# Kernel optimization log

Hardware: AMD Instinct MI355X
Metric: run time of the kernel (lower is better)

## Reference

```python
"""Two layers of a hybrid diffusion / flow-matching backbone over latent tokens.

Inputs:  x (BATCH, SEQ, D_MODEL) noisy latent tokens on a flattened grid of width GRID_W
         (row = t // GRID_W, column = t % GRID_W); c (BATCH, D_MODEL) conditioning vector;
         ctx (BATCH, CTX_LEN, D_MODEL) context tokens; c_ctx (D_MODEL,) learned modulation
         vector for context tokens; per-layer weights stacked along a leading DEPTH axis.
Output:  latent stream (BATCH, SEQ, D_MODEL).

Each layer: adaLN-modulated pre-RMSNorm -> one combined input projection -> three parallel
mixers (multi-scale centred pooling, differential attention, grouped-query attention), each
multiplied by its own SiLU gate path -> per-branch projection to D_MODEL merged with per-channel
sigmoid gates -> output projection -> adaLN-gated residual. Context tokens use the same weights,
are modulated by c_ctx and read only context; latent tokens read all context + all latent.
"""
import math
import jax
import jax.numpy as jnp
from jax import lax

D_MODEL = 1024
BATCH = 4
SEQ = 8192
DEPTH = 2

GRID_W = 64
CTX_LEN = 256
POOL_GROUPS = 4
POOL_GROUP_DIM = 128
POOL_WIDTH = POOL_GROUPS * POOL_GROUP_DIM
POOL_WINDOWS = (2, 4, 8, 16)
DIFF_HEADS = 4
DIFF_HEAD_DIM = 64
DIFF_WIDTH = DIFF_HEADS * 2 * DIFF_HEAD_DIM
GQA_HEADS = 8
GQA_KV_HEADS = 2
GQA_HEAD_DIM = 64
GQA_GROUP = GQA_HEADS // GQA_KV_HEADS
GQA_WIDTH = GQA_HEADS * GQA_HEAD_DIM
GQA_KV_WIDTH = GQA_KV_HEADS * GQA_HEAD_DIM
N_BRANCHES = 3
BRANCH_WIDTH = 512
IN_SPLITS = (POOL_WIDTH, POOL_WIDTH, DIFF_WIDTH, DIFF_WIDTH, DIFF_WIDTH, DIFF_WIDTH,
             GQA_WIDTH, GQA_KV_WIDTH, GQA_KV_WIDTH, GQA_WIDTH, N_BRANCHES * D_MODEL)
IN_WIDTH = 2 * POOL_WIDTH + 4 * DIFF_WIDTH + 2 * GQA_WIDTH + 2 * GQA_KV_WIDTH + N_BRANCHES * D_MODEL
ROPE_AXIS_DIM = 32
ROPE_BASE = 10000.0
Q_BLOCK = 128
NORM_EPS = 1e-6


def _rmsnorm(x, g):
    x32 = x.astype(jnp.float32)
    y = x32 * lax.rsqrt(jnp.mean(x32 * x32, axis=-1, keepdims=True) + NORM_EPS)
    return (y * g.astype(jnp.float32)).astype(x.dtype)


def _rope_tables(n):
    rows = n // GRID_W
    row = jnp.repeat(jnp.arange(rows, dtype=jnp.float32), GRID_W)
    col = jnp.tile(jnp.arange(GRID_W, dtype=jnp.float32), rows)
    inv = jnp.power(ROPE_BASE, -jnp.arange(0, ROPE_AXIS_DIM, 2, dtype=jnp.float32) / ROPE_AXIS_DIM)
    ang_r = row[:, None] * inv[None, :]
    ang_c = col[:, None] * inv[None, :]
    return (jnp.cos(ang_r), jnp.sin(ang_r), jnp.cos(ang_c), jnp.sin(ang_c))


def _rotate(x, cos, sin):
    m = x.shape[-1] // 2
    x1 = x[..., :m].astype(jnp.float32)
    x2 = x[..., m:].astype(jnp.float32)
    cos = cos[:, None, :]
    sin = sin[:, None, :]
    return jnp.concatenate([x1 * cos - x2 * sin, x1 * sin + x2 * cos], axis=-1).astype(x.dtype)


def _rope_2d(x, tables):
    cr, sr, cc, sc = tables
    return jnp.concatenate([_rotate(x[..., :ROPE_AXIS_DIM], cr, sr),
                            _rotate(x[..., ROPE_AXIS_DIM:], cc, sc)], axis=-1)


def _split_proj(p):
    out = []
    o = 0
    for w in IN_SPLITS:
        out.append(p[..., o:o + w])
        o += w
    return out


def _centred_mean_minus_self(u, window):
    n = u.shape[1]
    left = window // 2
    right = window - 1 - left
    u32 = u.astype(jnp.float32)
    cs = jnp.pad(jnp.cumsum(u32, axis=1), ((0, 0), (1, 0), (0, 0)))
    t = jnp.arange(n)
    hi = jnp.minimum(t + right + 1, n)
    lo = jnp.maximum(t - left, 0)
    s = jnp.take(cs, hi, axis=1) - jnp.take(cs, lo, axis=1)
    cnt = (hi - lo).astype(jnp.float32)[None, :, None]
    return (s / cnt - u32).astype(u.dtype)


def _pool_mixer(u, pool_w, pool_scale):
    b, n, _ = u.shape
    ug = u.reshape(b, n, POOL_GROUPS, POOL_GROUP_DIM)
    pooled = jnp.stack([_centred_mean_minus_self(ug[:, :, g], w) for g, w in enumerate(POOL_WINDOWS)], axis=2)
    mixed = jnp.einsum('bngc,gcd->bngd', pooled, pool_w).reshape(b, n, POOL_WIDTH)
    return mixed * pool_scale


def _heads(pieces, diff_q_norm, diff_k_norm, gqa_q_norm, gqa_k_norm, tables):
    b, n, _ = pieces[0].shape

    def prep(t, nh, g):
        t = _rmsnorm(t.reshape(b, n, nh, -1), g)
        return t if tables is None else _rope_2d(t, tables)

    dq = prep(pieces[2], 2 * DIFF_HEADS, diff_q_norm).reshape(b, n, DIFF_HEADS, 2, DIFF_HEAD_DIM)
    dk = prep(pieces[3], 2 * DIFF_HEADS, diff_k_norm).reshape(b, n, DIFF_HEADS, 2, DIFF_HEAD_DIM)
    dv = pieces[4].reshape(b, n, DIFF_HEADS, 2 * DIFF_HEAD_DIM)
    gq = prep(pieces[6], GQA_HEADS, gqa_q_norm).reshape(b, n, GQA_KV_HEADS, GQA_GROUP, GQA_HEAD_DIM)
    gk = prep(pieces[7], GQA_KV_HEADS, gqa_k_norm)
    gv = pieces[8].reshape(b, n, GQA_KV_HEADS, GQA_HEAD_DIM)
    return dq, dk, dv, gq, gk, gv


def _diff_core(q, k, v, lam):
    s = jnp.einsum('bqhcd,bkhcd->bhcqk', q, k).astype(jnp.float32) * (DIFF_HEAD_DIM ** -0.5)
    p = jax.nn.softmax(s, axis=-1)
    a = (p[:, :, 0] - lam * p[:, :, 1]).astype(v.dtype)
    return jnp.einsum('bhqk,bkhe->bqhe', a, v)


def _diff_post(o, diff_subln, lam_init):
    o = _rmsnorm(o, diff_subln) * (1.0 - lam_init)
    return o.reshape(o.shape[:2] + (DIFF_WIDTH,))


def _gqa_core(q, k, v):
    s = jnp.einsum('bqgrd,bkgd->bgrqk', q, k).astype(jnp.float32) * (GQA_HEAD_DIM ** -0.5)
    p = jax.nn.softmax(s, axis=-1).astype(v.dtype)
    return jnp.einsum('bgrqk,bkgd->bqgrd', p, v)


def _query_blocks(q):
    b, n = q.shape[:2]
    q = q.reshape((b, n // Q_BLOCK, Q_BLOCK) + q.shape[2:])
    return jnp.moveaxis(q, 1, 0)


def _merge_blocks(o):
    o = jnp.moveaxis(o, 0, 1)
    return o.reshape((o.shape[0], o.shape[1] * o.shape[2]) + o.shape[3:])


def _merge(pieces, pool_o, diff_o, gqa_o, w_branch, w_out):
    gqa_o = gqa_o.reshape(gqa_o.shape[:2] + (GQA_WIDTH,))
    b0 = pool_o * jax.nn.silu(pieces[1])
    b1 = diff_o * jax.nn.silu(pieces[5])
    b2 = gqa_o * jax.nn.silu(pieces[9])
    g0, g1, g2 = jnp.split(jax.nn.sigmoid(pieces[10]), N_BRANCHES, axis=-1)
    y = g0 * (b0 @ w_branch[0]) + g1 * (b1 @ w_branch[1]) + g2 * (b2 @ w_branch[2])
    return y @ w_out


def _layer(x, xc, c_act, cc_act, rope, lam_init, ctx_out,
           ada_w, ada_b, norm_g, w_in, pool_w, pool_scale,
           diff_q_norm, diff_k_norm, diff_lambda, diff_subln,
           gqa_q_norm, gqa_k_norm, w_branch, w_out):
    shift, scale, gate = jnp.split(c_act @ ada_w + ada_b, 3, axis=-1)
    shift_c, scale_c, gate_c = jnp.split(cc_act @ ada_w + ada_b, 3, axis=-1)
    h = _rmsnorm(x, norm_g) * (1.0 + scale[:, None, :]) + shift[:, None, :]
    hc = _rmsnorm(xc, norm_g) * (1.0 + scale_c) + shift_c
    p = _split_proj(h @ w_in)
    pc = _split_proj(hc @ w_in)
    dq, dk, dv, gq, gk, gv = _heads(p, diff_q_norm, diff_k_norm, gqa_q_norm, gqa_k_norm, rope)
    dqc, dkc, dvc, gqc, gkc, gvc = _heads(pc, diff_q_norm, diff_k_norm, gqa_q_norm, gqa_k_norm, None)
    lam_p = diff_lambda.astype(jnp.float32)
    lam = jnp.exp(jnp.sum(lam_p[0] * lam_p[1])) - jnp.exp(jnp.sum(lam_p[2] * lam_p[3])) + lam_init

    dk_all = jnp.concatenate([dkc, dk], axis=1)
    dv_all = jnp.concatenate([dvc, dv], axis=1)
    gk_all = jnp.concatenate([gkc, gk], axis=1)
    gv_all = jnp.concatenate([gvc, gv], axis=1)
    diff_o = _merge_blocks(lax.map(lambda qb: _diff_core(qb, dk_all, dv_all, lam), _query_blocks(dq)))
    gqa_o = _merge_blocks(lax.map(lambda qb: _gqa_core(qb, gk_all, gv_all), _query_blocks(gq)))
    pool_o = _pool_mixer(p[0], pool_w, pool_scale)
    out = _merge(p, pool_o, _diff_post(diff_o, diff_subln, lam_init), gqa_o, w_branch, w_out)
    x_new = x + gate[:, None, :] * out

    if ctx_out:
        diff_oc = _diff_core(dqc, dkc, dvc, lam)
        gqa_oc = _gqa_core(gqc, gkc, gvc)
        pool_oc = _pool_mixer(pc[0], pool_w, pool_scale)
        out_c = _merge(pc, pool_oc, _diff_post(diff_oc, diff_subln, lam_init), gqa_oc, w_branch, w_out)
        xc = xc + gate_c * out_c
    return x_new, xc


def setup_inputs(seed: int = 0) -> dict:
    key = jax.random.key(seed)
    ks = jax.random.split(key, 18)
    f32 = jnp.float32

    def nrm(k, shape, s):
        return jax.random.normal(k, shape, f32) * s

    def gain(k, shape):
        return 1.0 + 0.02 * jax.random.normal(k, shape, f32)

    return {
        "x": nrm(ks[0], (BATCH, SEQ, D_MODEL), 1.0),
        "c": nrm(ks[1], (BATCH, D_MODEL), 1.0),
        "ctx": nrm(ks[2], (BATCH, CTX_LEN, D_MODEL), 1.0),
        "c_ctx": nrm(ks[3], (D_MODEL,), 1.0),
        "ada_w": nrm(ks[4], (DEPTH, D_MODEL, 3 * D_MODEL), D_MODEL ** -0.5),
        "ada_b": nrm(ks[5], (DEPTH, 3 * D_MODEL), 0.01),
        "norm_g": gain(ks[6], (DEPTH, D_MODEL)),
        "w_in": nrm(ks[7], (DEPTH, D_MODEL, IN_WIDTH), D_MODEL ** -0.5),
        "pool_w": nrm(ks[8], (DEPTH, POOL_GROUPS, POOL_GROUP_DIM, POOL_GROUP_DIM), POOL_GROUP_DIM ** -0.5),
        "pool_scale": gain(ks[9], (DEPTH, POOL_WIDTH)),
        "diff_q_norm": gain(ks[10], (DEPTH, DIFF_HEAD_DIM)),
        "diff_k_norm": gain(ks[11], (DEPTH, DIFF_HEAD_DIM)),
        "diff_lambda": nrm(ks[12], (DEPTH, 4, DIFF_HEAD_DIM), 0.1),
        "diff_subln": gain(ks[13], (DEPTH, 2 * DIFF_HEAD_DIM)),
        "gqa_q_norm": gain(ks[14], (DEPTH, GQA_HEAD_DIM)),
        "gqa_k_norm": gain(ks[15], (DEPTH, GQA_HEAD_DIM)),
        "w_branch": nrm(ks[16], (DEPTH, N_BRANCHES, BRANCH_WIDTH, D_MODEL), BRANCH_WIDTH ** -0.5),
        "w_out": nrm(ks[17], (DEPTH, D_MODEL, D_MODEL), D_MODEL ** -0.5),
    }


def reference(x, c, ctx, c_ctx, ada_w, ada_b, norm_g, w_in, pool_w, pool_scale,
              diff_q_norm, diff_k_norm, diff_lambda, diff_subln, gqa_q_norm, gqa_k_norm,
              w_branch, w_out):
    rope = _rope_tables(x.shape[1])
    c_act = jax.nn.silu(c)
    cc_act = jax.nn.silu(c_ctx)
    xc = ctx
    for l in range(DEPTH):
        lam_init = 0.8 - 0.6 * math.exp(-0.3 * l)
        x, xc = _layer(x, xc, c_act, cc_act, rope, lam_init, l < DEPTH - 1,
                       ada_w[l], ada_b[l], norm_g[l], w_in[l], pool_w[l], pool_scale[l],
                       diff_q_norm[l], diff_k_norm[l], diff_lambda[l], diff_subln[l],
                       gqa_q_norm[l], gqa_k_norm[l], w_branch[l], w_out[l])
    return x
```

## Files before the change

kernel.hip:

```cpp
#include <hip/hip_runtime.h>
#include <hip/hip_cooperative_groups.h>
#include <cstdio>
namespace cg = cooperative_groups;

typedef unsigned short bf16_t;
typedef short bf16x8 __attribute__((ext_vector_type(8)));
typedef float f32x16 __attribute__((ext_vector_type(16)));
typedef float f32x4 __attribute__((ext_vector_type(4)));
typedef float f32x2 __attribute__((ext_vector_type(2)));
typedef unsigned u32x4 __attribute__((ext_vector_type(4)));
typedef unsigned u32x2 __attribute__((ext_vector_type(2)));
typedef __bf16 bf16v2 __attribute__((ext_vector_type(2)));

#define DI __device__ __forceinline__
#define MFMA(a, b, c) __builtin_amdgcn_mfma_f32_32x32x16_bf16((a), (b), (c), 0, 0, 0)

#ifndef MULTI_LAUNCH
#define MULTI_LAUNCH 0
#endif

constexpr int NLAT = 32768, NTOK = 33792, NKEY = 8448;
constexpr int PMW = 3072;
constexpr int C_U = 0, C_ZP = 512, C_DQ = 1024, C_ZD = 1536, C_GQ = 2048, C_ZG = 2560;
constexpr int TROW = 144;
constexpr int TILEB = 128 * TROW;
constexpr int SMEM_BYTES = 4 * TILEB;
constexpr int ABUF = 64 * TROW + 128 * TROW;
constexpr float LOG2E = 1.4426950408889634f;

struct Params {
  const float *x, *c, *ctx, *c_ctx, *ada_w, *ada_b, *norm_g, *w_in, *pool_w, *pool_scale, *dqn, *dkn, *dlam, *dsub, *gqn, *gkn, *w_branch, *w_out;
  float* out;
  float* mod;
  float* consts;
  bf16_t *WinT, *WbT, *WoT, *WpT, *h, *y, *Pm, *DK, *DVt, *GK, *GVt;
  float* xc1;
  float* stash;
  unsigned* gsc;
  unsigned* bar;
};

DI unsigned pack2(float a, float b) { f32x2 v = {a, b}; bf16v2 r = __builtin_convertvector(v, bf16v2); return __builtin_bit_cast(unsigned, r); }
DI bf16_t f2bf(float a) { return (bf16_t)(pack2(a, a) & 0xffffu); }
DI float bf2f(unsigned v) { return __uint_as_float(v << 16); }
DI float bflo(unsigned v) { return __uint_as_float(v << 16); }
DI float bfhi(unsigned v) { return __uint_as_float(v & 0xffff0000u); }
DI float fast_sigmoid(float v) { return __builtin_amdgcn_rcpf(1.f + __expf(-v)); }
DI float fast_silu(float v) { return v * fast_sigmoid(v); }
DI float wave_sum(float v) {
#pragma unroll
  for (int o = 32; o >= 1; o >>= 1) v += __shfl_xor(v, o);
  return v;
}
DI float wave_max(float v) {
#pragma unroll
  for (int o = 32; o >= 1; o >>= 1) v = fmaxf(v, __shfl_xor(v, o));
  return v;
}
DI int get_tid() { int t = threadIdx.x; asm volatile("" : "+v"(t)); return t; }
template <typename T> DI const T* opaque(const T* q) { asm volatile("" : "+s"(q)); return q; }
DI int crow(int reg, int h) { return (reg & 3) + 8 * (reg >> 2) + 4 * h; }

template <bool SWAP>
DI void gemm_kloop(f32x16 (&acc)[2][2], const bf16_t* __restrict__ A, int lda, const bf16_t* __restrict__ Bt, int ldb, int K, char* smem) {
  const int tid = get_tid(), lane = tid & 63, w = tid >> 6, wm = w >> 1, wn = w & 1, r = lane & 31, h = lane >> 5;
  const int srow = tid >> 3, sch = tid & 7;
  const unsigned ago = (unsigned)(srow * lda + sch * 8) * 2u, bgo = (unsigned)(srow * ldb + sch * 8) * 2u;
  const unsigned astep = (unsigned)lda * 64u, bstep = (unsigned)ldb * 64u;
  const char* Ab = (const char*)A; const char* Bb = (const char*)Bt;
  const int soff = srow * TROW + sch * 16;
  u32x4 ra[4], rb[4];
#pragma unroll
  for (int q = 0; q < 4; ++q) {
    ra[q] = *(const u32x4*)(Ab + (ago + q * astep));
    rb[q] = *(const u32x4*)(Bb + (bgo + q * bstep));
  }
#pragma unroll
  for (int q = 0; q < 4; ++q) {
    *(u32x4*)(smem + soff + q * 32 * TROW) = ra[q];
    *(u32x4*)(smem + TILEB + soff + q * 32 * TROW) = rb[q];
  }
  __syncthreads();
  const int nk = K >> 6;
  const int aoff = (64 * wm + r) * TROW + 16 * h;
  const int boff = TILEB + (64 * wn + r) * TROW + 16 * h;
  for (int kt = 0; kt < nk; ++kt) {
    const char* cur = smem + (kt & 1) * (2 * TILEB);
    if (kt + 1 < nk) {
#pragma unroll
      for (int q = 0; q < 4; ++q) {
        ra[q] = *(const u32x4*)(Ab + (ago + q * astep + (unsigned)(kt + 1) * 128u));
        rb[q] = *(const u32x4*)(Bb + (bgo + q * bstep + (unsigned)(kt + 1) * 128u));
      }
    }
#pragma unroll
    for (int t = 0; t < 4; ++t) {
      const bf16x8 a0 = *(const bf16x8*)(cur + aoff + 32 * t);
      const bf16x8 a1 = *(const bf16x8*)(cur + aoff + 32 * TROW + 32 * t);
      const bf16x8 b0 = *(const bf16x8*)(cur + boff + 32 * t);
      const bf16x8 b1 = *(const bf16x8*)(cur + boff + 32 * TROW + 32 * t);
      if (!SWAP) {
        acc[0][0] = MFMA(a0, b0, acc[0][0]); acc[0][1] = MFMA(a0, b1, acc[0][1]);
        acc[1][0] = MFMA(a1, b0, acc[1][0]); acc[1][1] = MFMA(a1, b1, acc[1][1]);
      } else {
        acc[0][0] = MFMA(b0, a0, acc[0][0]); acc[0][1] = MFMA(b1, a0, acc[0][1]);
        acc[1][0] = MFMA(b0, a1, acc[1][0]); acc[1][1] = MFMA(b1, a1, acc[1][1]);
      }
    }
    if (kt + 1 < nk) {
      char* nxt = smem + ((kt + 1) & 1) * (2 * TILEB);
#pragma unroll
      for (int q = 0; q < 4; ++q) {
        *(u32x4*)(nxt + soff + q * 32 * TROW) = ra[q];
        *(u32x4*)(nxt + TILEB + soff + q * 32 * TROW) = rb[q];
      }
    }
    __syncthreads();
  }
}

DI void zero_acc(f32x16 (&acc)[2][2]) {
#pragma unroll
  for (int i = 0; i < 2; ++i)
#pragma unroll
    for (int j = 0; j < 2; ++j)
#pragma unroll
      for (int e = 0; e < 16; ++e) acc[i][j][e] = 0.f;
}

struct TileWalk {
  int MP, wlast, kf, ktot, x, j, nbx;
  DI void init(int MT, int NT) {
    x = blockIdx.x & 7; j = blockIdx.x >> 3; nbx = gridDim.x >> 3;
    MP = MT >> 3; const int NP = (NT + 7) >> 3; wlast = NT - 8 * (NP - 1);
    const int nfullp = (NP - 1) * MP, totp = NP * MP;
    kf = (nfullp - x + 7) >> 3; if (kf < 0) kf = 0;
    ktot = (totp - x + 7) >> 3; if (ktot < 0) ktot = 0;
  }
  DI bool next(int& m, int& n) {
    int k, q;
    if (j < 64 * kf) { k = j >> 6; q = j & 63; }
    else { const int j2 = j - 64 * kf, pw = 8 * wlast; k = kf + j2 / pw; q = j2 % pw; }
    if (k >= ktot) return false;
    const int id = x + 8 * k, np = id / MP, mp = id % MP;
    m = mp * 8 + (q & 7); n = np * 8 + (q >> 3);
    j += nbx;
    return true;
  }
};

DI void transpose_tile(const float* __restrict__ src, int N, bf16_t* __restrict__ dst, int K, int kt, int nt, char* smem) {
  float* t = (float*)smem;
  const int tid = get_tid();
#pragma unroll
  for (int q = 0; q < 4; ++q) {
    const int idx = tid + 256 * q, row = idx >> 4, c4 = idx & 15;
    const f32x4 v = *(const f32x4*)(src + (size_t)(kt * 64 + row) * N + nt * 64 + c4 * 4);
    t[row * 65 + c4 * 4 + 0] = v[0]; t[row * 65 + c4 * 4 + 1] = v[1]; t[row * 65 + c4 * 4 + 2] = v[2]; t[row * 65 + c4 * 4 + 3] = v[3];
  }
  __syncthreads();
#pragma unroll
  for (int q = 0; q < 2; ++q) {
    const int idx = tid + 256 * q, jn = idx >> 3, kc = idx & 7;
    u32x4 o;
#pragma unroll
    for (int e = 0; e < 4; ++e) o[e] = pack2(t[(kc * 8 + 2 * e) * 65 + jn], t[(kc * 8 + 2 * e + 1) * 65 + jn]);
    *(u32x4*)(dst + (size_t)(nt * 64 + jn) * K + kt * 64 + kc * 8) = o;
  }
  __syncthreads();
}

DI void phase0(const Params& p, char* smem) {
  const int tid = get_tid(), lane = tid & 63, w = tid >> 6;
  constexpr int PER_L = 1856 + 384 + 256 + 16;
  constexpr int NTR = 2 * PER_L, NADA = 96;
  for (int u = blockIdx.x; u < NTR + NADA + 1; u += gridDim.x) {
    if (u < NTR) {
      const int l = u / PER_L; int r = u % PER_L;
      if (r < 1856) { transpose_tile(p.w_in + (size_t)l * 1024 * 7424, 7424, p.WinT + (size_t)l * 7424 * 1024, 1024, r / 116, r % 116, smem); }
      else if (r < 2240) { r -= 1856; const int i = r >> 7, r2 = r & 127;
        transpose_tile(p.w_branch + (size_t)(l * 3 + i) * 512 * 1024, 1024, p.WbT + (size_t)(l * 3 + i) * 1024 * 512, 512, r2 >> 4, r2 & 15, smem); }
      else if (r < 2496) { r -= 2240; transpose_tile(p.w_out + (size_t)l * 1024 * 1024, 1024, p.WoT + (size_t)l * 1024 * 1024, 1024, r >> 4, r & 15, smem); }
      else { r -= 2496; const int g = r >> 2;
        transpose_tile(p.pool_w + (size_t)(l * 4 + g) * 128 * 128, 128, p.WpT + (size_t)(l * 4 + g) * 128 * 128, 128, (r >> 1) & 1, r & 1, smem); }
    } else if (u < NTR + NADA) {
      const int a = u - NTR, l = a / 48, n0 = (a % 48) * 64;
      float* s = (float*)smem;
      for (int i = tid; i < 5 * 1024; i += 256) {
        const int rr = i >> 10, k = i & 1023;
        const float v = rr < 4 ? p.c[rr * 1024 + k] : p.c_ctx[k];
        s[i] = v / (1.f + __expf(-v));
      }
      __syncthreads();
      float a5[5] = {0.f, 0.f, 0.f, 0.f, 0.f};
      const float* wp = p.ada_w + (size_t)l * 1024 * 3072 + n0 + lane;
      for (int k = w * 256; k < w * 256 + 256; ++k) {
        const float wv = wp[(size_t)k * 3072];
#pragma unroll
        for (int rr = 0; rr < 5; ++rr) a5[rr] += s[rr * 1024 + k] * wv;
      }
      __syncthreads();
      float* part = (float*)smem + 5 * 1024;
#pragma unroll
      for (int rr = 0; rr < 5; ++rr) part[(w * 5 + rr) * 64 + lane] = a5[rr];
      __syncthreads();
      for (int i = tid; i < 5 * 64; i += 256) {
        const int rr = i >> 6, nn = i & 63;
        const float v = part[(0 * 5 + rr) * 64 + nn] + part[(1 * 5 + rr) * 64 + nn] + part[(2 * 5 + rr) * 64 + nn] + part[(3 * 5 + rr) * 64 + nn];
        p.mod[(l * 5 + rr) * 3072 + n0 + nn] = v + p.ada_b[l * 3072 + n0 + nn];
      }
      __syncthreads();
    } else {
      if (w == 0) {
        for (int l = 0; l < 2; ++l) {
          const float* lp = p.dlam + l * 256;
          const float s1 = wave_sum(lp[lane] * lp[64 + lane]);
          const float s2 = wave_sum(lp[128 + lane] * lp[192 + lane]);
          const float lam_init = 0.8f - 0.6f * expf(-0.3f * (float)l);
          const float lam = expf(s1) - expf(s2) + lam_init;
          const float mdq = wave_max(fabsf(p.dqn[l * 64 + lane])), mdk = wave_max(fabsf(p.dkn[l * 64 + lane]));
          const float mgq = wave_max(fabsf(p.gqn[l * 64 + lane])), mgk = wave_max(fabsf(p.gkn[l * 64 + lane]));
          if (lane == 0) {
            p.consts[l * 4 + 0] = lam;
            p.consts[l * 4 + 1] = -(LOG2E * 8.f * mdq * mdk);
            p.consts[l * 4 + 2] = -(LOG2E * 8.f * mgq * mgk);
            p.consts[l * 4 + 3] = lam_init;
          }
        }
      }
    }
  }
}

DI void phase1(const Params& p, int l) {
  const int tid = get_tid(), lane = tid & 63, w = tid >> 6;
  const float* xlat = l == 0 ? p.x : p.out;
  const float* xctx = l == 0 ? p.ctx : p.xc1;
  const float* g = p.norm_g + l * 1024;
  for (int rb = blockIdx.x * 4; rb < NTOK; rb += gridDim.x * 4) {
    const int row = rb + w;
    const float* src; int mr;
    if (row < NLAT) { src = xlat + (size_t)row * 1024; mr = row >> 13; } else { src = xctx + (size_t)(row - NLAT) * 1024; mr = 4; }
    const float* md = p.mod + (l * 5 + mr) * 3072;
    f32x4 v[4]; float ss = 0.f;
#pragma unroll
    for (int q = 0; q < 4; ++q) { v[q] = *(const f32x4*)(src + q * 256 + lane * 4); ss += v[q][0] * v[q][0] + v[q][1] * v[q][1] + v[q][2] * v[q][2] + v[q][3] * v[q][3]; }
    ss = wave_sum(ss);
    const float rstd = __builtin_amdgcn_rsqf(ss * (1.f / 1024.f) + 1e-6f);
#pragma unroll
    for (int q = 0; q < 4; ++q) {
      const int k = q * 256 + lane * 4;
      const f32x4 gg = *(const f32x4*)(g + k), sh = *(const f32x4*)(md + k), sc = *(const f32x4*)(md + 1024 + k);
      float o[4];
#pragma unroll
      for (int e = 0; e < 4; ++e) o[e] = v[q][e] * rstd * gg[e] * (1.f + sc[e]) + sh[e];
      u32x2 pk = {pack2(o[0], o[1]), pack2(o[2], o[3])};
      *(u32x2*)(p.h + (size_t)row * 1024 + k) = pk;
    }
  }
}

DI void p2_plain(const f32x16 (&acc)[2][2], bf16_t* __restrict__ dst  , bool silu) {
  const int tid = get_tid(), lane = tid & 63, w = tid >> 6, wm = w >> 1, wn = w & 1, r = lane & 31, h = lane >> 5;
#pragma unroll
  for (int i = 0; i < 2; ++i)
#pragma unroll
    for (int j = 0; j < 2; ++j)
#pragma unroll
      for (int e = 0; e < 16; ++e) {
        float v = acc[i][j][e];
        if (silu) v = fast_silu(v);
        dst[(size_t)(64 * wm + 32 * i + crow(e, h)) * PMW + 64 * wn + 32 * j + r] = f2bf(v);
      }
}

DI void p2_qk(const f32x16 (&acc)[2][2], bf16_t* __restrict__ dst, int ldd, const float* __restrict__ gn, bool rope, int t0, float oscale) {
  const int tid = get_tid(), lane = tid & 63, w = tid >> 6, wm = w >> 1, r = lane & 31, h = lane >> 5;
#pragma unroll
  for (int i = 0; i < 2; ++i) {
    const int tok = 64 * wm + 32 * i + r;
    float y[2][16]; float ss = 0.f;
#pragma unroll
    for (int j = 0; j < 2; ++j)
#pragma unroll
      for (int e = 0; e < 16; ++e) { y[j][e] = acc[i][j][e]; ss += y[j][e] * y[j][e]; }
    ss += __shfl_xor(ss, 32);
    const float rstd = __builtin_amdgcn_rsqf(ss * (1.f / 64.f) + 1e-6f);
#pragma unroll
    for (int j = 0; j < 2; ++j)
#pragma unroll
      for (int e = 0; e < 16; ++e) y[j][e] *= rstd * gn[32 * j + crow(e, h)];
    if (rope) {
      const int tseq = t0 + tok;
#pragma unroll
      for (int j = 0; j < 2; ++j) {
        const float pos = (float)(j == 0 ? (tseq >> 6) : (tseq & 63));
#pragma unroll
        for (int e = 0; e < 8; ++e) {
          const float m = (float)crow(e, h);
          const float ang = pos * __builtin_amdgcn_exp2f(m * -0.8304820237218406f);
          const float cs = __cosf(ang), sn = __sinf(ang);
          const float x1 = y[j][e], x2 = y[j][e + 8];
          y[j][e] = x1 * cs - x2 * sn; y[j][e + 8] = x1 * sn + x2 * cs;
        }
      }
    }
    bf16_t* drow = dst + (size_t)tok * ldd;
#pragma unroll
    for (int j = 0; j < 2; ++j)
#pragma unroll
      for (int g4 = 0; g4 < 4; ++g4) {
        u32x2 pk = {pack2(y[j][4 * g4] * oscale, y[j][4 * g4 + 1] * oscale), pack2(y[j][4 * g4 + 2] * oscale, y[j][4 * g4 + 3] * oscale)};
        *(u32x2*)(drow + 32 * j + 8 * g4 + 4 * h) = pk;
      }
  }
}

DI void p2_v(const f32x16 (&acc)[2][2], bf16_t* __restrict__ dst) {
  const int tid = get_tid(), lane = tid & 63, w = tid >> 6, wm = w >> 1, wn = w & 1, r = lane & 31, h = lane >> 5;
#pragma unroll
  for (int i = 0; i < 2; ++i)
#pragma unroll
    for (int j = 0; j < 2; ++j)
#pragma unroll
      for (int e = 0; e < 16; ++e)
        dst[(size_t)(64 * wn + 32 * j + crow(e, h)) * NKEY + 64 * wm + 32 * i + r] = f2bf(acc[i][j][e]);
}

DI void phase2(const Params& p, int l, char* smem) {
  const int w = get_tid() >> 6, wn = w & 1;
  const bf16_t* W = p.WinT + (size_t)l * 7424 * 1024;
  TileWalk tw; tw.init(264, 34);
  int mt, pn;
  while (tw.next(mt, pn)) {
    const int row0 = mt * 128;
    const bool isctx = mt >= 256;
    const int b = isctx ? ((mt - 256) >> 1) : (mt >> 6);
    const int t0 = isctx ? ((mt - 256) & 1) * 128 : (mt & 63) * 128;
    const int key0 = isctx ? t0 : 256 + t0;
    const bf16_t* A = p.h + (size_t)row0 * 1024;
    const bf16_t* Bt = W + (size_t)pn * 128 * 1024;
    f32x16 acc[2][2]; zero_acc(acc);
    const bool plain = pn < 8 || (pn >= 20 && pn < 24) || pn >= 30;
    if (plain) {
      gemm_kloop<false>(acc, A, 1024, Bt, 1024, 1024, smem);
      int pcol; bool silu;
      if (pn < 4) { pcol = pn * 128; silu = false; } else if (pn < 8) { pcol = pn * 128; silu = true; }
      else if (pn < 24) { pcol = pn * 128 - 1024; silu = true; } else { pcol = pn * 128 - 1280; silu = true; }
      p2_plain(acc, p.Pm + (size_t)row0 * PMW + pcol, silu);
    } else {
      gemm_kloop<true>(acc, A, 1024, Bt, 1024, 1024, smem);
      if (pn < 12) {
        p2_qk(acc, p.Pm + (size_t)row0 * PMW + pn * 128 + 64 * wn, PMW, p.dqn + l * 64, !isctx, t0, LOG2E * 0.125f);
      } else if (pn < 16) {
        p2_qk(acc, p.DK + ((size_t)b * NKEY + key0) * 512 + (pn - 12) * 128 + 64 * wn, 512, p.dkn + l * 64, !isctx, t0, 1.f);
      } else if (pn < 20) {
        p2_v(acc, p.DVt + ((size_t)b * 512 + (pn - 16) * 128) * NKEY + key0);
      } else if (pn < 28) {
        p2_qk(acc, p.Pm + (size_t)row0 * PMW + pn * 128 - 1024 + 64 * wn, PMW, p.gqn + l * 64, !isctx, t0, LOG2E * 0.125f);
      } else if (pn == 28) {
        p2_qk(acc, p.GK + ((size_t)b * NKEY + key0) * 128 + 64 * wn, 128, p.gkn + l * 64, !isctx, t0, 1.f);
      } else {
        p2_v(acc, p.GVt + ((size_t)b * 128) * NKEY + key0);
      }
    }
  }
}

template <int DV>
DI void attn_pass(f32x16 (&O)[DV / 32], float& lsum, const bf16x8 (&qf)[4], const bf16_t* __restrict__ Kb, int ldk, const bf16_t* __restrict__ Vt, int nkeys, float negC, char* smem) {
  constexpr int NV = DV / 32;
  const int tid = get_tid(), lane = tid & 63, r = lane & 31, h = lane >> 5;
  const int pr = (r & 19) | ((r & 4) << 1) | ((r & 8) >> 1);
  const int srow = tid >> 3, sch = tid & 7;
  const unsigned kgo = (unsigned)(srow * ldk + sch * 8) * 2u, vgo = (unsigned)(srow * NKEY + sch * 8) * 2u;
  const unsigned kstep = (unsigned)ldk * 64u;
  constexpr unsigned vstep = (unsigned)NKEY * 64u;
  const char* Kc = (const char*)Kb; const char* Vc = (const char*)Vt;
  const int soff = srow * TROW + sch * 16;
  u32x4 rk[2], rv[NV];
#pragma unroll
  for (int q = 0; q < 2; ++q) rk[q] = *(const u32x4*)(Kc + (kgo + q * kstep));
#pragma unroll
  for (int q = 0; q < NV; ++q) rv[q] = *(const u32x4*)(Vc + (vgo + q * vstep));
#pragma unroll
  for (int q = 0; q < 2; ++q) *(u32x4*)(smem + soff + q * 32 * TROW) = rk[q];
#pragma unroll
  for (int q = 0; q < NV; ++q) *(u32x4*)(smem + 64 * TROW + soff + q * 32 * TROW) = rv[q];
  __syncthreads();
#pragma unroll
  for (int bk = 0; bk < NV; ++bk)
#pragma unroll
    for (int e = 0; e < 16; ++e) O[bk][e] = 0.f;
  lsum = 0.f;
  const int koff = pr * TROW + 16 * h;
  const int voff = 64 * TROW + r * TROW + 16 * h;
  const int nt = nkeys >> 6;
  for (int kt = 0; kt < nt; ++kt) {
    const char* cur = smem + (kt & 1) * ABUF;
    if (kt + 1 < nt) {
#pragma unroll
      for (int q = 0; q < 2; ++q) rk[q] = *(const u32x4*)(Kc + (kgo + (unsigned)(2 * (kt + 1) + q) * kstep));
#pragma unroll
      for (int q = 0; q < NV; ++q) rv[q] = *(const u32x4*)(Vc + (vgo + q * vstep + (unsigned)(kt + 1) * 128u));
    }
#pragma unroll 1
    for (int sb = 0; sb < 2; ++sb) {
      f32x16 S;
#pragma unroll
      for (int e = 0; e < 16; ++e) S[e] = negC;
#pragma unroll
      for (int t = 0; t < 4; ++t) {
        const bf16x8 kf = *(const bf16x8*)(cur + koff + 32 * sb * TROW + 32 * t);
        S = MFMA(kf, qf[t], S);
      }
#pragma unroll
      for (int e = 0; e < 16; ++e) { S[e] = __builtin_amdgcn_exp2f(S[e]); lsum += S[e]; }
      bf16x8 pf[2];
#pragma unroll
      for (int s = 0; s < 2; ++s) {
        u32x4 pk = {pack2(S[8 * s], S[8 * s + 1]), pack2(S[8 * s + 2], S[8 * s + 3]), pack2(S[8 * s + 4], S[8 * s + 5]), pack2(S[8 * s + 6], S[8 * s + 7])};
        pf[s] = __builtin_bit_cast(bf16x8, pk);
      }
#pragma unroll
      for (int bk = 0; bk < NV; ++bk)
#pragma unroll
        for (int s = 0; s < 2; ++s) {
          const bf16x8 vf = *(const bf16x8*)(cur + voff + 32 * bk * TROW + 64 * sb + 32 * s);
          O[bk] = MFMA(vf, pf[s], O[bk]);
        }
    }
    if (kt + 1 < nt) {
      char* nxt = smem + ((kt + 1) & 1) * ABUF;
#pragma unroll
      for (int q = 0; q < 2; ++q) *(u32x4*)(nxt + soff + q * 32 * TROW) = rk[q];
#pragma unroll
      for (int q = 0; q < NV; ++q) *(u32x4*)(nxt + 64 * TROW + soff + q * 32 * TROW) = rv[q];
    }
    __syncthreads();
  }
}

DI void load_q(bf16x8 (&qf)[4], const bf16_t* __restrict__ qp  , int h) {
#pragma unroll
  for (int t = 0; t < 4; ++t) qf[t] = *(const bf16x8*)(qp + 16 * t + 8 * h);
}

DI void diff_unit(const Params& p, int l, int b, int hh, int qrow0, int nkeys, char* smem) {
  const int tid = get_tid(), lane = tid & 63, w = tid >> 6, r = lane & 31, h = lane >> 5;
  const float lam = p.consts[l * 4 + 0], negC = p.consts[l * 4 + 1], lam_init = p.consts[l * 4 + 3];
  const int qrow = qrow0 + 32 * w + r;
  const bf16_t* Vt = p.DVt + ((size_t)b * 512 + hh * 128) * NKEY;
  float* st = p.stash + (size_t)blockIdx.x * 16384 + w * 4096 + lane * 64;
  f32x16 O[4]; float ls; bf16x8 qf[4];
  float sc1 = 0.f;
#pragma unroll 1
  for (int c = 0; c < 2; ++c) {
    load_q(qf, p.Pm + (size_t)qrow * PMW + C_DQ + (2 * hh + c) * 64, h);
    attn_pass<128>(O, ls, qf, p.DK + (size_t)b * NKEY * 512 + (2 * hh + c) * 64, 512, Vt, nkeys, negC, smem);
    ls += __shfl_xor(ls, 32);
    if (c == 0) {
      const float inv = 1.f / ls;
#pragma unroll
      for (int bk = 0; bk < 4; ++bk)
#pragma unroll
        for (int g4 = 0; g4 < 4; ++g4) {
          const f32x4 v4 = {O[bk][4 * g4] * inv, O[bk][4 * g4 + 1] * inv, O[bk][4 * g4 + 2] * inv, O[bk][4 * g4 + 3] * inv};
          *(f32x4*)(st + bk * 16 + g4 * 4) = v4;
        }
    } else sc1 = -lam / ls;
  }
  float ss = 0.f;
#pragma unroll
  for (int bk = 0; bk < 4; ++bk)
#pragma unroll
    for (int g4 = 0; g4 < 4; ++g4) {
      const f32x4 s4 = *(const f32x4*)(st + bk * 16 + g4 * 4);
#pragma unroll
      for (int e = 0; e < 4; ++e) { const float v = s4[e] + sc1 * O[bk][4 * g4 + e]; O[bk][4 * g4 + e] = v; ss += v * v; }
    }
  ss += __shfl_xor(ss, 32);
  const float rs = __builtin_amdgcn_rsqf(ss * (1.f / 128.f) + 1e-6f) * (1.f - lam_init);
  const float* sub = opaque(p.dsub + l * 128);
  bf16_t* zrow = p.Pm + (size_t)qrow * PMW + C_ZD + hh * 128;
#pragma unroll
  for (int bk = 0; bk < 4; ++bk)
#pragma unroll
    for (int g4 = 0; g4 < 4; ++g4) {
      const int dv0 = 32 * bk + 8 * g4 + 4 * h;
      const u32x2 z = *(const u32x2*)(zrow + dv0);
      const f32x4 sg = *(const f32x4*)(sub + dv0);
      const float o0 = O[bk][4 * g4] * rs * sg[0] * bflo(z[0]), o1 = O[bk][4 * g4 + 1] * rs * sg[1] * bfhi(z[0]);
      const float o2 = O[bk][4 * g4 + 2] * rs * sg[2] * bflo(z[1]), o3 = O[bk][4 * g4 + 3] * rs * sg[3] * bfhi(z[1]);
      u32x2 pk = {pack2(o0, o1), pack2(o2, o3)};
      *(u32x2*)(zrow + dv0) = pk;
      asm volatile("" ::: "memory");
    }
}

DI void gqa_unit(const Params& p, int l, int b, int qh, int qrow0, int nkeys, char* smem) {
  const int tid = get_tid(), lane = tid & 63, w = tid >> 6, r = lane & 31, h = lane >> 5;
  const float negC = p.consts[l * 4 + 2];
  const int qrow = qrow0 + 32 * w + r, kvh = qh >> 2;
  f32x16 O[2]; float ls; bf16x8 qf[4];
  load_q(qf, p.Pm + (size_t)qrow * PMW + C_GQ + qh * 64, h);
  attn_pass<64>(O, ls, qf, p.GK + (size_t)b * NKEY * 128 + kvh * 64, 128, p.GVt + ((size_t)b * 128 + kvh * 64) * NKEY, nkeys, negC, smem);
  ls += __shfl_xor(ls, 32);
  const float inv = 1.f / ls;
  bf16_t* zrow = p.Pm + (size_t)qrow * PMW + C_ZG + qh * 64;
#pragma unroll
  for (int bk = 0; bk < 2; ++bk)
#pragma unroll
    for (int g4 = 0; g4 < 4; ++g4) {
      const int dv0 = 32 * bk + 8 * g4 + 4 * h;
      const u32x2 z = *(const u32x2*)(zrow + dv0);
      const float o0 = O[bk][4 * g4] * inv * bflo(z[0]), o1 = O[bk][4 * g4 + 1] * inv * bfhi(z[0]);
      const float o2 = O[bk][4 * g4 + 2] * inv * bflo(z[1]), o3 = O[bk][4 * g4 + 3] * inv * bfhi(z[1]);
      u32x2 pk = {pack2(o0, o1), pack2(o2, o3)};
      *(u32x2*)(zrow + dv0) = pk;
    }
}

DI void pool_unit(const Params& p, int l, int mt, int g, char* smem) {
  const int tid = get_tid(), lane = tid & 63, w = tid >> 6, wm = w >> 1, wn = w & 1, r = lane & 31, h = lane >> 5;
  const int row0 = mt * 128;
  int seq0, n, t0;
  if (mt < 256) { seq0 = (mt >> 6) * 8192; n = 8192; t0 = (mt & 63) * 128; }
  else { const int c = mt - 256; seq0 = NLAT + (c >> 1) * 256; n = 256; t0 = (c & 1) * 128; }
  const int wnd = 2 << g, left = wnd >> 1, right = wnd - 1 - left;
#pragma unroll 1
  for (int q = 0; q < 8; ++q) {
    const int idx = tid + 256 * q, tok = idx >> 4, ch = idx & 15;
    const int t = t0 + tok;
    const int lo = t - left < 0 ? 0 : t - left, hi = t + right + 1 > n ? n : t + right + 1;
    const bf16_t* up = p.Pm + (size_t)seq0 * PMW + C_U + g * 128 + ch * 8;
    float s[8] = {0.f, 0.f, 0.f, 0.f, 0.f, 0.f, 0.f, 0.f};
    for (int tt = lo; tt < hi; ++tt) {
      const u32x4 v = *(const u32x4*)(up + (size_t)tt * PMW);
#pragma unroll
      for (int e = 0; e < 4; ++e) { s[2 * e] += bflo(v[e]); s[2 * e + 1] += bfhi(v[e]); }
    }
    const u32x4 sv = *(const u32x4*)(up + (size_t)t * PMW);
    const float ic = 1.f / (float)(hi - lo);
    u32x4 o;
#pragma unroll
    for (int e = 0; e < 4; ++e) o[e] = pack2(s[2 * e] * ic - bflo(sv[e]), s[2 * e + 1] * ic - bfhi(sv[e]));
    *(u32x4*)(smem + (ch >> 3) * (2 * TILEB) + tok * TROW + (ch & 7) * 16) = o;
    const u32x4 wv = *(const u32x4*)(p.WpT + (size_t)(l * 4 + g) * 128 * 128 + (size_t)tok * 128 + ch * 8);
    *(u32x4*)(smem + (ch >> 3) * (2 * TILEB) + TILEB + tok * TROW + (ch & 7) * 16) = wv;
  }
  __syncthreads();
  f32x16 acc[2][2]; zero_acc(acc);
  const int aoff = (64 * wm + r) * TROW + 16 * h;
  const int boff = TILEB + (64 * wn + r) * TROW + 16 * h;
#pragma unroll
  for (int kt = 0; kt < 2; ++kt) {
    const char* cur = smem + kt * (2 * TILEB);
#pragma unroll
    for (int t = 0; t < 4; ++t) {
      const bf16x8 a0 = *(const bf16x8*)(cur + aoff + 32 * t);
      const bf16x8 a1 = *(const bf16x8*)(cur + aoff + 32 * TROW + 32 * t);
      const bf16x8 b0 = *(const bf16x8*)(cur + boff + 32 * t);
      const bf16x8 b1 = *(const bf16x8*)(cur + boff + 32 * TROW + 32 * t);
      acc[0][0] = MFMA(a0, b0, acc[0][0]); acc[0][1] = MFMA(a0, b1, acc[0][1]);
      acc[1][0] = MFMA(a1, b0, acc[1][0]); acc[1][1] = MFMA(a1, b1, acc[1][1]);
    }
  }
  __syncthreads();
  bf16_t* zp = p.Pm + (size_t)row0 * PMW + C_ZP + g * 128;
  const float* ps = p.pool_scale + l * 512 + g * 128;
#pragma unroll
  for (int i = 0; i < 2; ++i)
#pragma unroll
    for (int j = 0; j < 2; ++j) {
      const int nn = 64 * wn + 32 * j + r;
      const float sc = ps[nn];
#pragma unroll
      for (int e = 0; e < 16; ++e) {
        bf16_t* a = zp + (size_t)(64 * wm + 32 * i + crow(e, h)) * PMW + nn;
        *a = f2bf(acc[i][j][e] * sc * bf2f(*a));
      }
    }
}

DI void phase3(const Params& p, int l, char* smem) {
  const int nCtxD = l == 0 ? 32 : 0, nCtxG = l == 0 ? 64 : 0, nPool = (l == 0 ? 264 : 256) * 4;
  const int e1 = 1024, e2 = e1 + 2048, e3 = e2 + nCtxD, e4 = e3 + nCtxG, e5 = e4 + nPool;
  for (int i = blockIdx.x; i < e5; i += gridDim.x) {
    if (i < e1) {
      const int x = i & 7, j = i >> 3, bh = x + 8 * (j >> 6), qb = j & 63;
      diff_unit(p, l, bh >> 2, bh & 3, (bh >> 2) * 8192 + qb * 128, NKEY, smem);
    } else if (i < e2) {
      const int i2 = i - e1, x = i2 & 7, j = i2 >> 3, b = x >> 1, qh = (x & 1) * 4 + (j >> 6), qb = j & 63;
      gqa_unit(p, l, b, qh, b * 8192 + qb * 128, NKEY, smem);
    } else if (i < e3) {
      const int i3 = i - e2, b = i3 >> 3, hh = (i3 >> 1) & 3, qb = i3 & 1;
      diff_unit(p, l, b, hh, NLAT + b * 256 + qb * 128, 256, smem);
    } else if (i < e4) {
      const int i4 = i - e3, b = i4 >> 4, qh = (i4 >> 1) & 7, qb = i4 & 1;
      gqa_unit(p, l, b, qh, NLAT + b * 256 + qb * 128, 256, smem);
    } else {
      const int i5 = i - e4;
      pool_unit(p, l, i5 >> 2, i5 & 3, smem);
    }
  }
}

DI void phase4(const Params& p, int l, char* smem) {
  const int tid = get_tid(), lane = tid & 63, w = tid >> 6, wm = w >> 1, wn = w & 1, r = lane & 31, h = lane >> 5;
  const bf16_t* W = p.WinT + (size_t)l * 7424 * 1024;
  TileWalk tw; tw.init(l == 0 ? 264 : 256, 8);
  int mt, pn;
  while (tw.next(mt, pn)) {
    const int row0 = mt * 128, n0 = pn * 128;
    unsigned* gs = p.gsc + ((size_t)blockIdx.x * 256 + tid) * 96;
#pragma unroll 1
    for (int i = 0; i < 3; ++i) {
      f32x16 acc[2][2]; zero_acc(acc);
      gemm_kloop<false>(acc, p.h + (size_t)row0 * 1024, 1024, W + (size_t)(4352 + i * 1024 + n0) * 1024, 1024, 1024, smem);
#pragma unroll
      for (int a = 0; a < 2; ++a)
#pragma unroll
        for (int c = 0; c < 2; ++c)
#pragma unroll
          for (int e4 = 0; e4 < 2; ++e4) {
            u32x4 g4v;
#pragma unroll
            for (int e = 0; e < 4; ++e) g4v[e] = pack2(fast_sigmoid(acc[a][c][8 * e4 + 2 * e]), fast_sigmoid(acc[a][c][8 * e4 + 2 * e + 1]));
            *(u32x4*)(gs + i * 32 + (a * 2 + c) * 8 + e4 * 4) = g4v;
          }
    }
    f32x16 yacc[2][2]; zero_acc(yacc);
#pragma unroll 1
    for (int i = 0; i < 3; ++i) {
      f32x16 acc[2][2]; zero_acc(acc);
      const int zc = i == 0 ? C_ZP : (i == 1 ? C_ZD : C_ZG);
      gemm_kloop<false>(acc, p.Pm + (size_t)row0 * PMW + zc, PMW, p.WbT + ((size_t)(l * 3 + i) * 1024 + n0) * 512, 512, 512, smem);
#pragma unroll
      for (int a = 0; a < 2; ++a)
#pragma unroll
        for (int c = 0; c < 2; ++c) {
#pragma unroll
          for (int e4 = 0; e4 < 2; ++e4) {
            const u32x4 g4v = *(const u32x4*)(gs + i * 32 + (a * 2 + c) * 8 + e4 * 4);
#pragma unroll
            for (int e = 0; e < 4; ++e) {
              yacc[a][c][8 * e4 + 2 * e] += bflo(g4v[e]) * acc[a][c][8 * e4 + 2 * e];
              yacc[a][c][8 * e4 + 2 * e + 1] += bfhi(g4v[e]) * acc[a][c][8 * e4 + 2 * e + 1];
            }
          }
          asm volatile("" ::: "memory");
        }
    }
    bf16_t* dst = p.y + (size_t)row0 * 1024 + n0;
#pragma unroll
    for (int a = 0; a < 2; ++a)
#pragma unroll
      for (int c = 0; c < 2; ++c)
#pragma unroll
        for (int e = 0; e < 16; ++e)
          dst[(size_t)(64 * wm + 32 * a + crow(e, h)) * 1024 + 64 * wn + 32 * c + r] = f2bf(yacc[a][c][e]);
  }
}

DI void phase5(const Params& p, int l, char* smem) {
  const int tid = get_tid(), lane = tid & 63, w = tid >> 6, wm = w >> 1, wn = w & 1, r = lane & 31, h = lane >> 5;
  const float* xlat = l == 0 ? p.x : p.out;
  TileWalk tw; tw.init(l == 0 ? 264 : 256, 8);
  int mt, pn;
  while (tw.next(mt, pn)) {
    const int row0 = mt * 128, n0 = pn * 128;
    f32x16 acc[2][2]; zero_acc(acc);
    gemm_kloop<false>(acc, p.y + (size_t)row0 * 1024, 1024, p.WoT + ((size_t)l * 1024 + n0) * 1024, 1024, 1024, smem);
    const bool isctx = mt >= 256;
    const float* src = isctx ? p.ctx + (size_t)(row0 - NLAT) * 1024 : xlat + (size_t)row0 * 1024;
    float* dst = isctx ? p.xc1 + (size_t)(row0 - NLAT) * 1024 : p.out + (size_t)row0 * 1024;
    const float* gate = p.mod + (l * 5 + (isctx ? 4 : (mt >> 6))) * 3072 + 2048 + n0;
#pragma unroll
    for (int a = 0; a < 2; ++a)
#pragma unroll
      for (int c = 0; c < 2; ++c) {
        const int nn = 64 * wn + 32 * c + r;
        const float gt = gate[nn];
#pragma unroll
        for (int e = 0; e < 16; ++e) {
          const size_t o = (size_t)(64 * wm + 32 * a + crow(e, h)) * 1024 + n0 + nn;
          dst[o] = src[o] + gt * acc[a][c][e];
        }
      }
  }
}

DI void grid_barrier(unsigned* ctr, unsigned& target) {
  __syncthreads();
  if (threadIdx.x == 0) {
    target += gridDim.x;
    __builtin_amdgcn_fence(__ATOMIC_RELEASE, "agent");
    asm volatile("s_waitcnt vmcnt(0)" ::: "memory");
    __hip_atomic_fetch_add(ctr, 1u, __ATOMIC_RELAXED, __HIP_MEMORY_SCOPE_AGENT);
    while (__hip_atomic_load(ctr, __ATOMIC_RELAXED, __HIP_MEMORY_SCOPE_AGENT) < target) __builtin_amdgcn_s_sleep(2);
    __builtin_amdgcn_fence(__ATOMIC_ACQUIRE, "agent");
    asm volatile("s_waitcnt vmcnt(0)" ::: "memory");
  }
  __syncthreads();
}

__global__ void __launch_bounds__(256, 2) fwd_kernel(Params p, int ph0, int ph1) {
  __shared__ __attribute__((aligned(16))) char smem[SMEM_BYTES];
  cg::grid_group grid = cg::this_grid();
  unsigned bar_target = 0;
  for (int ph = ph0; ph < ph1; ++ph) {
#ifndef PHMASK
#define PHMASK 63
#endif
    if (ph == 0) { if (PHMASK & 1) phase0(p, smem); }
    else {
      const int l = (ph - 1) / 5, s = (ph - 1) % 5;
      if (s == 0) { if (PHMASK & 2) phase1(p, l); }
      else if (s == 1) { if (PHMASK & 4) phase2(p, l, smem); }
      else if (s == 2) { if (PHMASK & 8) phase3(p, l, smem); }
      else if (s == 3) { if (PHMASK & 16) phase4(p, l, smem); }
      else { if (PHMASK & 32) phase5(p, l, smem); }
    }
    if (ph + 1 < ph1) {
      if (ph1 > 64) grid.sync();
      else grid_barrier(p.bar, bar_target);
    }
  }
}

extern "C" void kernel_launch(void* const* d_in, const int* in_sizes, int n_in, void* d_out, int out_size,
                              void* d_ws, size_t ws_size, hipStream_t stream) {
  static int grid_blocks = 0;
  if (!grid_blocks) {
    int dev = 0, cus = 0, per_cu = 0;
    (void)hipGetDevice(&dev);
    (void)hipDeviceGetAttribute(&cus, hipDeviceAttributeMultiprocessorCount, dev);
    (void)hipOccupancyMaxActiveBlocksPerMultiprocessor(&per_cu, fwd_kernel, 256, 0);
    if (per_cu > 2) per_cu = 2;
    if (per_cu < 1) per_cu = 1;
    grid_blocks = (cus * per_cu) & ~7;
  }
  Params p{};
  p.x = (const float*)d_in[0]; p.c = (const float*)d_in[1]; p.ctx = (const float*)d_in[2]; p.c_ctx = (const float*)d_in[3];
  p.ada_w = (const float*)d_in[4]; p.ada_b = (const float*)d_in[5]; p.norm_g = (const float*)d_in[6]; p.w_in = (const float*)d_in[7];
  p.pool_w = (const float*)d_in[8]; p.pool_scale = (const float*)d_in[9]; p.dqn = (const float*)d_in[10]; p.dkn = (const float*)d_in[11];
  p.dlam = (const float*)d_in[12]; p.dsub = (const float*)d_in[13]; p.gqn = (const float*)d_in[14]; p.gkn = (const float*)d_in[15];
  p.w_branch = (const float*)d_in[16]; p.w_out = (const float*)d_in[17];
  p.out = (float*)d_out;
  char* ws = (char*)d_ws; size_t off = 0;
  auto take = [&](size_t bytes) { char* q = ws + off; off += (bytes + 255) & ~(size_t)255; return q; };
  p.mod = (float*)take(2 * 5 * 3072 * 4);
  p.consts = (float*)take(256);
  p.bar = (unsigned*)take(256);
  p.WinT = (bf16_t*)take((size_t)2 * 7424 * 1024 * 2);
  p.WbT = (bf16_t*)take((size_t)2 * 3 * 1024 * 512 * 2);
  p.WoT = (bf16_t*)take((size_t)2 * 1024 * 1024 * 2);
  p.WpT = (bf16_t*)take((size_t)2 * 4 * 128 * 128 * 2);
  p.h = (bf16_t*)take((size_t)NTOK * 1024 * 2);
  p.y = (bf16_t*)take((size_t)NTOK * 1024 * 2);
  p.Pm = (bf16_t*)take((size_t)NTOK * PMW * 2);
  p.DK = (bf16_t*)take((size_t)4 * NKEY * 512 * 2);
  p.DVt = (bf16_t*)take((size_t)4 * NKEY * 512 * 2);
  p.GK = (bf16_t*)take((size_t)4 * NKEY * 128 * 2);
  p.GVt = (bf16_t*)take((size_t)4 * NKEY * 128 * 2);
  p.xc1 = (float*)take((size_t)1024 * 1024 * 4);
  p.gsc = (unsigned*)p.DK;
  p.stash = (float*)p.y;
  if (off > ws_size) { fprintf(stderr, "workspace too small: need %zu have %zu\n", off, ws_size); return; }
#if MULTI_LAUNCH
  for (int ph = 0; ph < 11; ++ph) hipLaunchKernelGGL(fwd_kernel, dim3(grid_blocks), dim3(256), 0, stream, p, ph, ph + 1);
#else
  (void)hipMemsetAsync(p.bar, 0, 256, stream);
  int ph0 = 0, ph1 = 11;
  void* args[] = {&p, &ph0, &ph1};
  hipError_t e = hipLaunchCooperativeKernel((void*)fwd_kernel, dim3(grid_blocks), dim3(256), args, 0, stream);
  if (e != hipSuccess) fprintf(stderr, "cooperative launch failed: %s (grid %d)\n", hipGetErrorString(e), grid_blocks);
#endif
}
```

Before: 6.977 ms.

## Replace GEMM core with 256x256 tiles, direct-to-LDS loads and 512-thread blocks

Swaps the 128x128 register-staged GEMM loop for a 256x256-tile, 8-wave GEMM. It uses global_load_lds direct-to-LDS copies, a swizzled LDS layout, 16x16x32 MFMAs with priority hints and a ping-pong multi-stage pipeline that prefetches the next tile across unit boundaries. Blocks grow to 512 threads at one block per CU. The tile walker, the transposes, the adaLN and norm phases, and the projection epilogues are all re-indexed for the larger tiles. The aim is more operand reuse per LDS byte and overlap of global loads with MFMA work. In exchange, register pressure rises and tail imbalance grows with fewer, larger tiles.

```diff
diff --git a/kernel.hip b/kernel.hip
--- a/kernel.hip
+++ b/kernel.hip
@@ -24,7 +24,10 @@
 constexpr int C_U = 0, C_ZP = 512, C_DQ = 1024, C_ZD = 1536, C_GQ = 2048, C_ZG = 2560;
 constexpr int TROW = 144;
 constexpr int TILEB = 128 * TROW;
-constexpr int SMEM_BYTES = 4 * TILEB;
+constexpr int TILE256 = 256 * TROW;
+constexpr int STAGE8 = 2 * TILE256;
+constexpr int SMEM_BYTES = 2 * STAGE8;
+constexpr int GRP_SMEM = STAGE8;
 constexpr int ABUF = 64 * TROW + 128 * TROW;
 constexpr float LOG2E = 1.4426950408889634f;
 
@@ -61,65 +64,121 @@
 template <typename T> DI const T* opaque(const T* q) { asm volatile("" : "+s"(q)); return q; }
 DI int crow(int reg, int h) { return (reg & 3) + 8 * (reg >> 2) + 4 * h; }
 
-template <bool SWAP>
-DI void gemm_kloop(f32x16 (&acc)[2][2], const bf16_t* __restrict__ A, int lda, const bf16_t* __restrict__ Bt, int ldb, int K, char* smem) {
-  const int tid = get_tid(), lane = tid & 63, w = tid >> 6, wm = w >> 1, wn = w & 1, r = lane & 31, h = lane >> 5;
-  const int srow = tid >> 3, sch = tid & 7;
-  const unsigned ago = (unsigned)(srow * lda + sch * 8) * 2u, bgo = (unsigned)(srow * ldb + sch * 8) * 2u;
-  const unsigned astep = (unsigned)lda * 64u, bstep = (unsigned)ldb * 64u;
-  const char* Ab = (const char*)A; const char* Bb = (const char*)Bt;
-  const int soff = srow * TROW + sch * 16;
-  u32x4 ra[4], rb[4];
-#pragma unroll
-  for (int q = 0; q < 4; ++q) {
-    ra[q] = *(const u32x4*)(Ab + (ago + q * astep));
-    rb[q] = *(const u32x4*)(Bb + (bgo + q * bstep));
-  }
-#pragma unroll
-  for (int q = 0; q < 4; ++q) {
-    *(u32x4*)(smem + soff + q * 32 * TROW) = ra[q];
-    *(u32x4*)(smem + TILEB + soff + q * 32 * TROW) = rb[q];
-  }
-  __syncthreads();
-  const int nk = K >> 6;
-  const int aoff = (64 * wm + r) * TROW + 16 * h;
-  const int boff = TILEB + (64 * wn + r) * TROW + 16 * h;
-  for (int kt = 0; kt < nk; ++kt) {
-    const char* cur = smem + (kt & 1) * (2 * TILEB);
-    if (kt + 1 < nk) {
-#pragma unroll
-      for (int q = 0; q < 4; ++q) {
-        ra[q] = *(const u32x4*)(Ab + (ago + q * astep + (unsigned)(kt + 1) * 128u));
-        rb[q] = *(const u32x4*)(Bb + (bgo + q * bstep + (unsigned)(kt + 1) * 128u));
-      }
-    }
-#pragma unroll
-    for (int t = 0; t < 4; ++t) {
-      const bf16x8 a0 = *(const bf16x8*)(cur + aoff + 32 * t);
-      const bf16x8 a1 = *(const bf16x8*)(cur + aoff + 32 * TROW + 32 * t);
-      const bf16x8 b0 = *(const bf16x8*)(cur + boff + 32 * t);
-      const bf16x8 b1 = *(const bf16x8*)(cur + boff + 32 * TROW + 32 * t);
-      if (!SWAP) {
-        acc[0][0] = MFMA(a0, b0, acc[0][0]); acc[0][1] = MFMA(a0, b1, acc[0][1]);
-        acc[1][0] = MFMA(a1, b0, acc[1][0]); acc[1][1] = MFMA(a1, b1, acc[1][1]);
-      } else {
-        acc[0][0] = MFMA(b0, a0, acc[0][0]); acc[0][1] = MFMA(b1, a0, acc[0][1]);
-        acc[1][0] = MFMA(b0, a1, acc[1][0]); acc[1][1] = MFMA(b1, a1, acc[1][1]);
-      }
-    }
-    if (kt + 1 < nk) {
-      char* nxt = smem + ((kt + 1) & 1) * (2 * TILEB);
-#pragma unroll
-      for (int q = 0; q < 4; ++q) {
-        *(u32x4*)(nxt + soff + q * 32 * TROW) = ra[q];
-        *(u32x4*)(nxt + TILEB + soff + q * 32 * TROW) = rb[q];
-      }
-    }
-    __syncthreads();
-  }
-}
-
-DI void zero_acc(f32x16 (&acc)[2][2]) {
+namespace g8 {
+#define G8_LAS __attribute__((address_space(3)))
+constexpr int BK = 64, HALF = 128, HTB = HALF * BK * 2, STAGE_BYTES = 8 * HTB;
+DI int lds_byte(int r, int c) { const int st = (r >> 4) * 2 + (c >> 5), rr = r & 15, cc = c & 31, ob = rr * 64 + cc * 2; return st * 1024 + (ob ^ (((ob >> 9) & 1) << 5)); }
+DI void stage_rc(int b, int& R, int& C) { const int st = b / 1024, sb = b % 1024, swz = sb ^ (((sb >> 9) & 1) << 5); R = (st >> 1) * 16 + swz / 64; C = (st & 1) * 32 + (swz % 64) / 2; }
+
+struct Unit {
+  const char* A; const char* B;
+  int lda2, ldb2;
+  int nt;
+  int kind, i0, i1, i2;
+};
+
+template <bool SIGMA, class Sched, class Epi>
+DI void gemm_phase(char* smem, const Sched& S, const Epi& E) {
+  G8_LAS unsigned char* lds = (G8_LAS unsigned char*)smem;
+  const int tid = get_tid(), wid = __builtin_amdgcn_readfirstlane(tid >> 6), lane = tid & 63, wr = wid >> 2, wc = wid & 3, fr = lane & 15, fq = lane >> 4;
+  int Rn[2], Rb[2], C2[2];
+#pragma unroll
+  for (int i = 0; i < 2; ++i) { int R, C; stage_rc(tid * 16 + i * 8192, R, C); Rn[i] = R; Rb[i] = SIGMA ? 64 * (R >> 5) + (R & 31) : R; C2[i] = C * 2; }
+  const unsigned ldsw = (unsigned)wid * 1024u;
+  const int aoff = lds_byte(wr * 64 + fr, fq * 8), boff = lds_byte(wc * 32 + fr, fq * 8);
+#define G8_SA(b, h) (((b) * 2 + (h)) * HTB)
+#define G8_SB(b, h) ((4 + (b) * 2 + (h)) * HTB)
+#define G8_STAGE(bufoff, gbase, RR, ld2) do { \
+    __builtin_amdgcn_global_load_lds((const unsigned*)((const char*)(gbase) + (unsigned)((RR)[0] * (ld2) + C2[0])), (G8_LAS unsigned*)(lds + (bufoff) + ldsw), 16, 0, 0); \
+    __builtin_amdgcn_global_load_lds((const unsigned*)((const char*)(gbase) + (unsigned)((RR)[1] * (ld2) + C2[1])), (G8_LAS unsigned*)(lds + (bufoff) + ldsw + 8192), 16, 0, 0); } while (0)
+#define G8_LDA(dst, b, h) do { _Pragma("unroll") for (int m = 0; m < 4; ++m) _Pragma("unroll") for (int k = 0; k < 2; ++k) dst[m][k] = *(const G8_LAS bf16x8*)(lds + G8_SA(b, h) + aoff + m * 2048 + k * 1024); } while (0)
+#define G8_LDB(dst, b, h) do { _Pragma("unroll") for (int n = 0; n < 2; ++n) _Pragma("unroll") for (int k = 0; k < 2; ++k) dst[n][k] = *(const G8_LAS bf16x8*)(lds + G8_SB(b, h) + boff + n * 2048 + k * 1024); } while (0)
+#define G8_MMA(ai, bj, At, Bt) do { __builtin_amdgcn_s_setprio(1); _Pragma("unroll") for (int m = 0; m < 4; ++m) _Pragma("unroll") for (int n = 0; n < 2; ++n) _Pragma("unroll") for (int k = 0; k < 2; ++k) \
+    acc[ai][bj][m][n] = __builtin_amdgcn_mfma_f32_16x16x32_bf16(Bt[n][k], At[m][k], acc[ai][bj][m][n], 0, 0, 0); __builtin_amdgcn_s_setprio(0); } while (0)
+#define G8_WAIT_V(n) asm volatile("s_waitcnt vmcnt(" #n ")" ::: "memory")
+#define G8_WAIT_L(n) asm volatile("s_waitcnt lgkmcnt(" #n ")" ::: "memory")
+#define G8_BAR __builtin_amdgcn_s_barrier()
+#define G8_SCHED __builtin_amdgcn_sched_barrier(0)
+  Unit cur, nxt; int ui = 0;
+  if (!S.next(0, cur)) return;
+  f32x4 acc[2][2][4][2];
+#pragma unroll
+  for (int a = 0; a < 2; ++a)
+#pragma unroll
+    for (int b = 0; b < 2; ++b)
+#pragma unroll
+      for (int m = 0; m < 4; ++m)
+#pragma unroll
+        for (int n = 0; n < 2; ++n) acc[a][b][m][n] = (f32x4){0.f, 0.f, 0.f, 0.f};
+  bf16x8 At[4][2], B0[2][2], B1[2][2];
+  int lA = cur.lda2, lB = cur.ldb2;
+  unsigned hA = (unsigned)(HALF * lA), hB = (unsigned)((SIGMA ? 32 : HALF) * lB);
+  const size_t kstep = (size_t)(BK * 2);
+  const char* cA = cur.A; const char* cB = cur.B;
+  G8_STAGE(G8_SB(0, 0), cB, Rb, lB); G8_STAGE(G8_SA(0, 0), cA, Rn, lA); G8_STAGE(G8_SB(0, 1), cB + hB, Rb, lB); G8_STAGE(G8_SA(0, 1), cA + hA, Rn, lA);
+  if (wr == 1) G8_BAR;
+  G8_WAIT_V(4); G8_BAR;
+  G8_STAGE(G8_SB(1, 0), cB + kstep, Rb, lB); G8_STAGE(G8_SA(1, 0), cA + kstep, Rn, lA); G8_STAGE(G8_SB(1, 1), cB + hB + kstep, Rb, lB);
+  G8_WAIT_V(6); G8_BAR;
+  for (;;) {
+    const bool has_next = S.next(ui + 1, nxt);
+    const char* nA = has_next ? nxt.A : cA; const char* nB = has_next ? nxt.B : cB;
+    const int nlA = has_next ? nxt.lda2 : lA, nlB = has_next ? nxt.ldb2 : lB;
+    const unsigned nhA = (unsigned)(HALF * nlA), nhB = (unsigned)((SIGMA ? 32 : HALF) * nlB);
+    const int nt = cur.nt;
+    for (int t = 0; t < nt; t += 2) {
+      const bool last = (t == nt - 2);
+      const char* a1 = cA + (size_t)(t + 1) * kstep;
+      const char* a2 = last ? nA : cA + (size_t)(t + 2) * kstep; const char* b2 = last ? nB : cB + (size_t)(t + 2) * kstep;
+      const char* a3 = a2 + kstep; const char* b3 = b2 + kstep;
+      const int xlA = last ? nlA : lA, xlB = last ? nlB : lB;
+      const unsigned xhA = last ? nhA : hA, xhB = last ? nhB : hB;
+      G8_LDB(B0, 0, 0); G8_SCHED; G8_LDA(At, 0, 0); G8_STAGE(G8_SA(1, 1), a1 + hA, Rn, lA);
+      G8_WAIT_L(8); G8_BAR; G8_WAIT_L(0); G8_MMA(0, 0, At, B0); G8_BAR; G8_SCHED;
+      G8_LDB(B1, 0, 1); G8_STAGE(G8_SB(0, 0), b2, Rb, xlB);
+      G8_BAR; G8_WAIT_L(0); G8_MMA(0, 1, At, B1); G8_BAR;
+      G8_LDA(At, 0, 1); G8_STAGE(G8_SA(0, 0), a2, Rn, xlA);
+      G8_BAR; G8_WAIT_L(0); G8_MMA(1, 0, At, B0); G8_BAR; G8_SCHED;
+      G8_STAGE(G8_SB(0, 1), b2 + xhB, Rb, xlB);
+      G8_WAIT_V(6); G8_BAR; G8_MMA(1, 1, At, B1); G8_BAR;
+      G8_LDB(B0, 1, 0); G8_SCHED; G8_LDA(At, 1, 0); G8_STAGE(G8_SA(0, 1), a2 + xhA, Rn, xlA);
+      G8_WAIT_L(8); G8_BAR; G8_WAIT_L(0); G8_MMA(0, 0, At, B0); G8_BAR; G8_SCHED;
+      G8_LDB(B1, 1, 1); G8_STAGE(G8_SB(1, 0), b3, Rb, xlB);
+      G8_BAR; G8_WAIT_L(0); G8_MMA(0, 1, At, B1); G8_BAR;
+      G8_LDA(At, 1, 1); G8_STAGE(G8_SA(1, 0), a3, Rn, xlA);
+      G8_BAR; G8_WAIT_L(0); G8_MMA(1, 0, At, B0); G8_BAR; G8_SCHED;
+      G8_STAGE(G8_SB(1, 1), b3 + xhB, Rb, xlB);
+      G8_WAIT_V(6); G8_BAR; G8_MMA(1, 1, At, B1); G8_BAR;
+    }
+    E(acc, cur, wr, wc, fr, fq);
+    if (!has_next) break;
+#pragma unroll
+    for (int a = 0; a < 2; ++a)
+#pragma unroll
+      for (int b = 0; b < 2; ++b)
+#pragma unroll
+        for (int m = 0; m < 4; ++m)
+#pragma unroll
+          for (int n = 0; n < 2; ++n) acc[a][b][m][n] = (f32x4){0.f, 0.f, 0.f, 0.f};
+    cur = nxt; cA = nA; cB = nB; lA = nlA; lB = nlB; hA = nhA; hB = nhB; ++ui;
+  }
+  G8_WAIT_V(0);
+  if (wr == 0) G8_BAR;
+  G8_BAR;
+#undef G8_SA
+#undef G8_SB
+#undef G8_STAGE
+#undef G8_LDA
+#undef G8_LDB
+#undef G8_MMA
+#undef G8_WAIT_V
+#undef G8_WAIT_L
+#undef G8_BAR
+#undef G8_SCHED
+}
+}
+
+DI void zero_acc22(f32x16 (&acc)[2][2]) {
 #pragma unroll
   for (int i = 0; i < 2; ++i)
 #pragma unroll
@@ -129,22 +188,26 @@
 }
 
 struct TileWalk {
-  int MP, wlast, kf, ktot, x, j, nbx;
+  int MP, pwf, wlast, nfull, npart, extra, NPf, x, lb, nbx;
   DI void init(int MT, int NT) {
-    x = blockIdx.x & 7; j = blockIdx.x >> 3; nbx = gridDim.x >> 3;
-    MP = MT >> 3; const int NP = (NT + 7) >> 3; wlast = NT - 8 * (NP - 1);
-    const int nfullp = (NP - 1) * MP, totp = NP * MP;
-    kf = (nfullp - x + 7) >> 3; if (kf < 0) kf = 0;
-    ktot = (totp - x + 7) >> 3; if (ktot < 0) ktot = 0;
-  }
-  DI bool next(int& m, int& n) {
-    int k, q;
-    if (j < 64 * kf) { k = j >> 6; q = j & 63; }
-    else { const int j2 = j - 64 * kf, pw = 8 * wlast; k = kf + j2 / pw; q = j2 % pw; }
-    if (k >= ktot) return false;
-    const int id = x + 8 * k, np = id / MP, mp = id % MP;
-    m = mp * 8 + (q & 7); n = np * 8 + (q >> 3);
-    j += nbx;
+    x = blockIdx.x & 7; lb = blockIdx.x >> 3; nbx = gridDim.x >> 3;
+    MP = MT >> 2;
+    if (NT <= 8) { pwf = NT; NPf = 1; wlast = 0; nfull = MP; npart = 0; }
+    else { pwf = 8; NPf = NT >> 3; wlast = NT - 8 * NPf; nfull = NPf * MP; npart = wlast ? MP : 0; }
+    extra = nfull & 7;
+  }
+  DI bool at(int it, int& m, int& n) const {
+    const int j = lb + it * nbx;
+    const int kf = x < nfull ? (nfull - x + 7) >> 3 : 0, tf = 4 * pwf;
+    if (j < kf * tf) {
+      const int k = j / tf, q = j % tf, id = x + 8 * k, np = id / MP, mp = id % MP;
+      m = mp * 4 + (q & 3); n = np * 8 + (q >> 2);
+    } else {
+      if (npart == 0 || x < extra) return false;
+      const int j2 = j - kf * tf, tp = 4 * wlast, pj = (x - extra) + (8 - extra) * (j2 / tp), q = j2 % tp;
+      if (pj >= npart) return false;
+      m = pj * 4 + (q & 3); n = NPf * 8 + (q >> 2);
+    }
     return true;
   }
 };
@@ -153,15 +216,14 @@
   float* t = (float*)smem;
   const int tid = get_tid();
 #pragma unroll
-  for (int q = 0; q < 4; ++q) {
-    const int idx = tid + 256 * q, row = idx >> 4, c4 = idx & 15;
+  for (int q = 0; q < 2; ++q) {
+    const int idx = tid + 512 * q, row = idx >> 4, c4 = idx & 15;
     const f32x4 v = *(const f32x4*)(src + (size_t)(kt * 64 + row) * N + nt * 64 + c4 * 4);
     t[row * 65 + c4 * 4 + 0] = v[0]; t[row * 65 + c4 * 4 + 1] = v[1]; t[row * 65 + c4 * 4 + 2] = v[2]; t[row * 65 + c4 * 4 + 3] = v[3];
   }
   __syncthreads();
-#pragma unroll
-  for (int q = 0; q < 2; ++q) {
-    const int idx = tid + 256 * q, jn = idx >> 3, kc = idx & 7;
+  {
+    const int jn = tid >> 3, kc = tid & 7;
     u32x4 o;
 #pragma unroll
     for (int e = 0; e < 4; ++e) o[e] = pack2(t[(kc * 8 + 2 * e) * 65 + jn], t[(kc * 8 + 2 * e + 1) * 65 + jn]);
@@ -186,7 +248,7 @@
     } else if (u < NTR + NADA) {
       const int a = u - NTR, l = a / 48, n0 = (a % 48) * 64;
       float* s = (float*)smem;
-      for (int i = tid; i < 5 * 1024; i += 256) {
+      for (int i = tid; i < 5 * 1024; i += 512) {
         const int rr = i >> 10, k = i & 1023;
         const float v = rr < 4 ? p.c[rr * 1024 + k] : p.c_ctx[k];
         s[i] = v / (1.f + __expf(-v));
@@ -194,7 +256,7 @@
       __syncthreads();
       float a5[5] = {0.f, 0.f, 0.f, 0.f, 0.f};
       const float* wp = p.ada_w + (size_t)l * 1024 * 3072 + n0 + lane;
-      for (int k = w * 256; k < w * 256 + 256; ++k) {
+      for (int k = w * 128; k < w * 128 + 128; ++k) {
         const float wv = wp[(size_t)k * 3072];
 #pragma unroll
         for (int rr = 0; rr < 5; ++rr) a5[rr] += s[rr * 1024 + k] * wv;
@@ -204,9 +266,11 @@
 #pragma unroll
       for (int rr = 0; rr < 5; ++rr) part[(w * 5 + rr) * 64 + lane] = a5[rr];
       __syncthreads();
-      for (int i = tid; i < 5 * 64; i += 256) {
+      for (int i = tid; i < 5 * 64; i += 512) {
         const int rr = i >> 6, nn = i & 63;
-        const float v = part[(0 * 5 + rr) * 64 + nn] + part[(1 * 5 + rr) * 64 + nn] + part[(2 * 5 + rr) * 64 + nn] + part[(3 * 5 + rr) * 64 + nn];
+        float v = 0.f;
+#pragma unroll
+        for (int ww = 0; ww < 8; ++ww) v += part[(ww * 5 + rr) * 64 + nn];
         p.mod[(l * 5 + rr) * 3072 + n0 + nn] = v + p.ada_b[l * 3072 + n0 + nn];
       }
       __syncthreads();
@@ -237,7 +301,7 @@
   const float* xlat = l == 0 ? p.x : p.out;
   const float* xctx = l == 0 ? p.ctx : p.xc1;
   const float* g = p.norm_g + l * 1024;
-  for (int rb = blockIdx.x * 4; rb < NTOK; rb += gridDim.x * 4) {
+  for (int rb = blockIdx.x * 8; rb < NTOK; rb += gridDim.x * 8) {
     const int row = rb + w;
     const float* src; int mr;
     if (row < NLAT) { src = xlat + (size_t)row * 1024; mr = row >> 13; } else { src = xctx + (size_t)(row - NLAT) * 1024; mr = 4; }
@@ -260,117 +324,147 @@
   }
 }
 
-DI void p2_plain(const f32x16 (&acc)[2][2], bf16_t* __restrict__ dst  , bool silu) {
-  const int tid = get_tid(), lane = tid & 63, w = tid >> 6, wm = w >> 1, wn = w & 1, r = lane & 31, h = lane >> 5;
-#pragma unroll
-  for (int i = 0; i < 2; ++i)
-#pragma unroll
-    for (int j = 0; j < 2; ++j)
-#pragma unroll
-      for (int e = 0; e < 16; ++e) {
-        float v = acc[i][j][e];
-        if (silu) v = fast_silu(v);
-        dst[(size_t)(64 * wm + 32 * i + crow(e, h)) * PMW + 64 * wn + 32 * j + r] = f2bf(v);
-      }
-}
-
-DI void p2_qk(const f32x16 (&acc)[2][2], bf16_t* __restrict__ dst, int ldd, const float* __restrict__ gn, bool rope, int t0, float oscale) {
-  const int tid = get_tid(), lane = tid & 63, w = tid >> 6, wm = w >> 1, r = lane & 31, h = lane >> 5;
-#pragma unroll
-  for (int i = 0; i < 2; ++i) {
-    const int tok = 64 * wm + 32 * i + r;
-    float y[2][16]; float ss = 0.f;
-#pragma unroll
-    for (int j = 0; j < 2; ++j)
-#pragma unroll
-      for (int e = 0; e < 16; ++e) { y[j][e] = acc[i][j][e]; ss += y[j][e] * y[j][e]; }
-    ss += __shfl_xor(ss, 32);
-    const float rstd = __builtin_amdgcn_rsqf(ss * (1.f / 64.f) + 1e-6f);
-#pragma unroll
-    for (int j = 0; j < 2; ++j)
-#pragma unroll
-      for (int e = 0; e < 16; ++e) y[j][e] *= rstd * gn[32 * j + crow(e, h)];
-    if (rope) {
-      const int tseq = t0 + tok;
-#pragma unroll
-      for (int j = 0; j < 2; ++j) {
-        const float pos = (float)(j == 0 ? (tseq >> 6) : (tseq & 63));
-#pragma unroll
-        for (int e = 0; e < 8; ++e) {
-          const float m = (float)crow(e, h);
-          const float ang = pos * __builtin_amdgcn_exp2f(m * -0.8304820237218406f);
-          const float cs = __cosf(ang), sn = __sinf(ang);
-          const float x1 = y[j][e], x2 = y[j][e + 8];
-          y[j][e] = x1 * cs - x2 * sn; y[j][e + 8] = x1 * sn + x2 * cs;
-        }
-      }
-    }
-    bf16_t* drow = dst + (size_t)tok * ldd;
-#pragma unroll
-    for (int j = 0; j < 2; ++j)
-#pragma unroll
-      for (int g4 = 0; g4 < 4; ++g4) {
-        u32x2 pk = {pack2(y[j][4 * g4] * oscale, y[j][4 * g4 + 1] * oscale), pack2(y[j][4 * g4 + 2] * oscale, y[j][4 * g4 + 3] * oscale)};
-        *(u32x2*)(drow + 32 * j + 8 * g4 + 4 * h) = pk;
-      }
-  }
-}
-
-DI void p2_v(const f32x16 (&acc)[2][2], bf16_t* __restrict__ dst) {
-  const int tid = get_tid(), lane = tid & 63, w = tid >> 6, wm = w >> 1, wn = w & 1, r = lane & 31, h = lane >> 5;
-#pragma unroll
-  for (int i = 0; i < 2; ++i)
-#pragma unroll
-    for (int j = 0; j < 2; ++j)
-#pragma unroll
-      for (int e = 0; e < 16; ++e)
-        dst[(size_t)(64 * wn + 32 * j + crow(e, h)) * NKEY + 64 * wm + 32 * i + r] = f2bf(acc[i][j][e]);
-}
-
-DI void phase2(const Params& p, int l, char* smem) {
-  const int w = get_tid() >> 6, wn = w & 1;
-  const bf16_t* W = p.WinT + (size_t)l * 7424 * 1024;
-  TileWalk tw; tw.init(264, 34);
-  int mt, pn;
-  while (tw.next(mt, pn)) {
-    const int row0 = mt * 128;
-    const bool isctx = mt >= 256;
-    const int b = isctx ? ((mt - 256) >> 1) : (mt >> 6);
-    const int t0 = isctx ? ((mt - 256) & 1) * 128 : (mt & 63) * 128;
-    const int key0 = isctx ? t0 : 256 + t0;
-    const bf16_t* A = p.h + (size_t)row0 * 1024;
-    const bf16_t* Bt = W + (size_t)pn * 128 * 1024;
-    f32x16 acc[2][2]; zero_acc(acc);
+struct Sched2 {
+  TileWalk tw; const char* h; const char* W;
+  DI bool next(int i, g8::Unit& u) const {
+    int mt, pn2;
+    if (!tw.at(i, mt, pn2)) return false;
+    u.A = h + (size_t)mt * 256 * 2048; u.B = W + (size_t)pn2 * 256 * 2048; u.lda2 = 2048; u.ldb2 = 2048; u.nt = 16;
+    u.kind = 0; u.i0 = mt; u.i1 = pn2; u.i2 = 0;
+    return true;
+  }
+};
+struct Epi2 {
+  const Params& p; int l;
+  DI void operator()(const f32x4 (&acc)[2][2][4][2], const g8::Unit& u, int wr, int wc, int fr, int fq) const {
+    const int mt = u.i0, pn2 = u.i1, row0 = mt * 256;
+    const bool isctx = mt >= 128;
+    const int b = isctx ? (mt - 128) : (mt >> 5);
+    const int t0 = isctx ? 0 : (mt & 31) * 256;
+    const int key0 = isctx ? 0 : 256 + t0;
+    const int pn = 2 * pn2 + (wc >> 1), hc = (wc & 1) * 64;
     const bool plain = pn < 8 || (pn >= 20 && pn < 24) || pn >= 30;
     if (plain) {
-      gemm_kloop<false>(acc, A, 1024, Bt, 1024, 1024, smem);
       int pcol; bool silu;
       if (pn < 4) { pcol = pn * 128; silu = false; } else if (pn < 8) { pcol = pn * 128; silu = true; }
       else if (pn < 24) { pcol = pn * 128 - 1024; silu = true; } else { pcol = pn * 128 - 1280; silu = true; }
-      p2_plain(acc, p.Pm + (size_t)row0 * PMW + pcol, silu);
+      char* dstb = (char*)(p.Pm + (size_t)row0 * PMW + pcol + hc);
+      unsigned lo = (unsigned)((64 * wr + fr) * PMW + 4 * fq) * 2u;
+      asm volatile("" : "+v"(lo));
+#pragma unroll
+      for (int ai = 0; ai < 2; ++ai)
+#pragma unroll
+        for (int m = 0; m < 4; ++m) {
+#pragma unroll
+          for (int bj = 0; bj < 2; ++bj)
+#pragma unroll
+            for (int n = 0; n < 2; ++n) {
+              f32x4 v = acc[ai][bj][m][n];
+              if (silu) { v[0] = fast_silu(v[0]); v[1] = fast_silu(v[1]); v[2] = fast_silu(v[2]); v[3] = fast_silu(v[3]); }
+              u32x2 pk = {pack2(v[0], v[1]), pack2(v[2], v[3])};
+              *(u32x2*)(dstb + (lo + (unsigned)(((128 * ai + 16 * m) * PMW + 32 * bj + 16 * n) * 2))) = pk;
+            }
+          asm volatile("" ::: "memory");
+        }
+    } else if ((pn >= 16 && pn < 20) || pn == 29) {
+      char* dstb = (char*)(pn == 29 ? p.GVt + ((size_t)b * 128 + hc) * NKEY + key0 : p.DVt + ((size_t)b * 512 + (pn - 16) * 128 + hc) * NKEY + key0);
+      unsigned lo = (unsigned)((4 * fq) * NKEY + 64 * wr + fr) * 2u;
+      asm volatile("" : "+v"(lo));
+#pragma unroll
+      for (int ai = 0; ai < 2; ++ai)
+#pragma unroll
+        for (int m = 0; m < 4; ++m) {
+#pragma unroll
+          for (int bj = 0; bj < 2; ++bj)
+#pragma unroll
+            for (int n = 0; n < 2; ++n)
+#pragma unroll
+              for (int j = 0; j < 4; ++j)
+                *(bf16_t*)(dstb + (lo + (unsigned)(((32 * bj + 16 * n + j) * NKEY + 128 * ai + 16 * m) * 2))) = f2bf(acc[ai][bj][m][n][j]);
+          asm volatile("" ::: "memory");
+        }
     } else {
-      gemm_kloop<true>(acc, A, 1024, Bt, 1024, 1024, smem);
-      if (pn < 12) {
-        p2_qk(acc, p.Pm + (size_t)row0 * PMW + pn * 128 + 64 * wn, PMW, p.dqn + l * 64, !isctx, t0, LOG2E * 0.125f);
-      } else if (pn < 16) {
-        p2_qk(acc, p.DK + ((size_t)b * NKEY + key0) * 512 + (pn - 12) * 128 + 64 * wn, 512, p.dkn + l * 64, !isctx, t0, 1.f);
-      } else if (pn < 20) {
-        p2_v(acc, p.DVt + ((size_t)b * 512 + (pn - 16) * 128) * NKEY + key0);
-      } else if (pn < 28) {
-        p2_qk(acc, p.Pm + (size_t)row0 * PMW + pn * 128 - 1024 + 64 * wn, PMW, p.gqn + l * 64, !isctx, t0, LOG2E * 0.125f);
-      } else if (pn == 28) {
-        p2_qk(acc, p.GK + ((size_t)b * NKEY + key0) * 128 + 64 * wn, 128, p.gkn + l * 64, !isctx, t0, 1.f);
-      } else {
-        p2_v(acc, p.GVt + ((size_t)b * 128) * NKEY + key0);
-      }
-    }
+      const float* gn; bf16_t* dst; int ldd; float oscale;
+      if (pn < 12) { gn = p.dqn + l * 64; dst = p.Pm + (size_t)row0 * PMW + pn * 128 + hc; ldd = PMW; oscale = LOG2E * 0.125f; }
+      else if (pn < 16) { gn = p.dkn + l * 64; dst = p.DK + ((size_t)b * NKEY + key0) * 512 + (pn - 12) * 128 + hc; ldd = 512; oscale = 1.f; }
+      else if (pn < 28) { gn = p.gqn + l * 64; dst = p.Pm + (size_t)row0 * PMW + pn * 128 - 1024 + hc; ldd = PMW; oscale = LOG2E * 0.125f; }
+      else { gn = p.gkn + l * 64; dst = p.GK + ((size_t)b * NKEY + key0) * 128 + hc; ldd = 128; oscale = 1.f; }
+      gn = opaque(gn);
+      int fro = fr; asm volatile("" : "+v"(fro));
+      float inv[4];
+#pragma unroll
+      for (int j = 0; j < 4; ++j) inv[j] = __builtin_amdgcn_exp2f((float)(4 * (fro >> 30) + 4 * fq + j) * -0.8304820237218406f);
+#pragma unroll
+      for (int ai = 0; ai < 2; ++ai)
+#pragma unroll
+        for (int m = 0; m < 4; ++m) {
+          const int tok = 128 * ai + 64 * wr + 16 * m + fro;
+          f32x4 y[2][2]; float ss = 0.f;
+#pragma unroll
+          for (int bj = 0; bj < 2; ++bj)
+#pragma unroll
+            for (int n = 0; n < 2; ++n) { y[bj][n] = acc[ai][bj][m][n]; ss += y[bj][n][0] * y[bj][n][0] + y[bj][n][1] * y[bj][n][1] + y[bj][n][2] * y[bj][n][2] + y[bj][n][3] * y[bj][n][3]; }
+          ss += __shfl_xor(ss, 16); ss += __shfl_xor(ss, 32);
+          const float rstd = __builtin_amdgcn_rsqf(ss * (1.f / 64.f) + 1e-6f) ;
+#pragma unroll
+          for (int bj = 0; bj < 2; ++bj)
+#pragma unroll
+            for (int n = 0; n < 2; ++n) {
+              const f32x4 g4 = *(const f32x4*)(gn + 32 * bj + 16 * n + 4 * fq);
+#pragma unroll
+              for (int j = 0; j < 4; ++j) y[bj][n][j] *= rstd * g4[j];
+            }
+          if (!isctx) {
+            const int tseq = t0 + tok;
+#pragma unroll
+            for (int bj = 0; bj < 2; ++bj) {
+              const float pos = (float)(bj == 0 ? (tseq >> 6) : (tseq & 63));
+#pragma unroll
+              for (int j = 0; j < 4; ++j) {
+                const float ang = pos * inv[j];
+                const float cs = __cosf(ang), sn = __sinf(ang);
+                const float x1 = y[bj][0][j], x2 = y[bj][1][j];
+                y[bj][0][j] = x1 * cs - x2 * sn; y[bj][1][j] = x1 * sn + x2 * cs;
+              }
+            }
+          }
+          const unsigned ro = (unsigned)(tok * ldd + 4 * fq) * 2u;
+#pragma unroll
+          for (int bj = 0; bj < 2; ++bj)
+#pragma unroll
+            for (int n = 0; n < 2; ++n) {
+              u32x2 pk = {pack2(y[bj][n][0] * oscale, y[bj][n][1] * oscale), pack2(y[bj][n][2] * oscale, y[bj][n][3] * oscale)};
+              *(u32x2*)((char*)dst + (ro + (unsigned)((32 * bj + 16 * n) * 2))) = pk;
+            }
+          asm volatile("" ::: "memory");
+          __builtin_amdgcn_sched_barrier(0);
+        }
+    }
+  }
+};
+
+DI void phase2(const Params& p, int l, char* smem) {
+  Sched2 S; S.tw.init(132, 17); S.h = (const char*)p.h; S.W = (const char*)(p.WinT + (size_t)l * 7424 * 1024);
+  Epi2 E{p, l};
+  g8::gemm_phase<true>(smem, S, E);
+}
+
+DI void softmax_step(f32x16& S, float& l0, float& l1, bf16x8 (&pf)[2]) {
+#pragma unroll
+  for (int e = 0; e < 16; ++e) S[e] = __builtin_amdgcn_exp2f(S[e]);
+#pragma unroll
+  for (int e = 0; e < 8; ++e) { l0 += S[2 * e]; l1 += S[2 * e + 1]; }
+#pragma unroll
+  for (int s = 0; s < 2; ++s) {
+    u32x4 pk = {pack2(S[8 * s], S[8 * s + 1]), pack2(S[8 * s + 2], S[8 * s + 3]), pack2(S[8 * s + 4], S[8 * s + 5]), pack2(S[8 * s + 6], S[8 * s + 7])};
+    pf[s] = __builtin_bit_cast(bf16x8, pk);
   }
 }
 
 template <int DV>
-DI void attn_pass(f32x16 (&O)[DV / 32], float& lsum, const bf16x8 (&qf)[4], const bf16_t* __restrict__ Kb, int ldk, const bf16_t* __restrict__ Vt, int nkeys, float negC, char* smem) {
+DI void attn_pass(f32x16 (&O)[DV / 32], float& lsum, const bf16x8 (&qf)[4], const bf16_t* __restrict__ Kb, int ldk, const bf16_t* __restrict__ Vt, int nkeys, char* smem) {
   constexpr int NV = DV / 32;
-  const int tid = get_tid(), lane = tid & 63, r = lane & 31, h = lane >> 5;
+  const int tid = (get_tid() & 255), lane = tid & 63, r = lane & 31, h = lane >> 5;
   const int pr = (r & 19) | ((r & 4) << 1) | ((r & 8) >> 1);
   const int srow = tid >> 3, sch = tid & 7;
   const unsigned kgo = (unsigned)(srow * ldk + sch * 8) * 2u, vgo = (unsigned)(srow * NKEY + sch * 8) * 2u;
@@ -378,6 +472,7 @@
   constexpr unsigned vstep = (unsigned)NKEY * 64u;
   const char* Kc = (const char*)Kb; const char* Vc = (const char*)Vt;
   const int soff = srow * TROW + sch * 16;
+  const int nt = nkeys >> 6;
   u32x4 rk[2], rv[NV];
 #pragma unroll
   for (int q = 0; q < 2; ++q) rk[q] = *(const u32x4*)(Kc + (kgo + q * kstep));
@@ -387,58 +482,83 @@
   for (int q = 0; q < 2; ++q) *(u32x4*)(smem + soff + q * 32 * TROW) = rk[q];
 #pragma unroll
   for (int q = 0; q < NV; ++q) *(u32x4*)(smem + 64 * TROW + soff + q * 32 * TROW) = rv[q];
+  if (nt > 1) {
+#pragma unroll
+    for (int q = 0; q < 2; ++q) rk[q] = *(const u32x4*)(Kc + (kgo + (unsigned)(2 + q) * kstep));
+#pragma unroll
+    for (int q = 0; q < NV; ++q) rv[q] = *(const u32x4*)(Vc + (vgo + q * vstep + 128u));
+  }
   __syncthreads();
 #pragma unroll
   for (int bk = 0; bk < NV; ++bk)
 #pragma unroll
     for (int e = 0; e < 16; ++e) O[bk][e] = 0.f;
-  lsum = 0.f;
+  float l0 = 0.f, l1 = 0.f;
   const int koff = pr * TROW + 16 * h;
   const int voff = 64 * TROW + r * TROW + 16 * h;
-  const int nt = nkeys >> 6;
+  f32x16 S0, S1;
+  {
+#pragma unroll
+    for (int e = 0; e < 16; ++e) S0[e] = 0.f;
+#pragma unroll
+    for (int t = 0; t < 4; ++t) { const bf16x8 kf = *(const bf16x8*)(smem + koff + 32 * t); S0 = MFMA(kf, qf[t], S0); }
+  }
   for (int kt = 0; kt < nt; ++kt) {
     const char* cur = smem + (kt & 1) * ABUF;
+    char* nxt = smem + ((kt + 1) & 1) * ABUF;
+    bf16x8 pf[2];
+    {
+      bf16x8 kf[4];
+#pragma unroll
+      for (int t = 0; t < 4; ++t) kf[t] = *(const bf16x8*)(cur + koff + 32 * TROW + 32 * t);
+#pragma unroll
+      for (int e = 0; e < 16; ++e) S1[e] = 0.f;
+#pragma unroll
+      for (int t = 0; t < 4; ++t) S1 = MFMA(kf[t], qf[t], S1);
+    }
+    softmax_step(S0, l0, l1, pf);
+#pragma unroll
+    for (int bk = 0; bk < NV; ++bk)
+#pragma unroll
+      for (int s = 0; s < 2; ++s) {
+        const bf16x8 vf = *(const bf16x8*)(cur + voff + 32 * bk * TROW + 32 * s);
+        O[bk] = MFMA(vf, pf[s], O[bk]);
+      }
+    bf16x8 vf1[NV][2];
+#pragma unroll
+    for (int bk = 0; bk < NV; ++bk)
+#pragma unroll
+      for (int s = 0; s < 2; ++s) vf1[bk][s] = *(const bf16x8*)(cur + voff + 32 * bk * TROW + 64 + 32 * s);
     if (kt + 1 < nt) {
 #pragma unroll
-      for (int q = 0; q < 2; ++q) rk[q] = *(const u32x4*)(Kc + (kgo + (unsigned)(2 * (kt + 1) + q) * kstep));
-#pragma unroll
-      for (int q = 0; q < NV; ++q) rv[q] = *(const u32x4*)(Vc + (vgo + q * vstep + (unsigned)(kt + 1) * 128u));
-    }
-#pragma unroll 1
-    for (int sb = 0; sb < 2; ++sb) {
-      f32x16 S;
-#pragma unroll
-      for (int e = 0; e < 16; ++e) S[e] = negC;
-#pragma unroll
-      for (int t = 0; t < 4; ++t) {
-        const bf16x8 kf = *(const bf16x8*)(cur + koff + 32 * sb * TROW + 32 * t);
-        S = MFMA(kf, qf[t], S);
+      for (int q = 0; q < 2; ++q) *(u32x4*)(nxt + soff + q * 32 * TROW) = rk[q];
+#pragma unroll
+      for (int q = 0; q < NV; ++q) *(u32x4*)(nxt + 64 * TROW + soff + q * 32 * TROW) = rv[q];
+      if (kt + 2 < nt) {
+#pragma unroll
+        for (int q = 0; q < 2; ++q) rk[q] = *(const u32x4*)(Kc + (kgo + (unsigned)(2 * (kt + 2) + q) * kstep));
+#pragma unroll
+        for (int q = 0; q < NV; ++q) rv[q] = *(const u32x4*)(Vc + (vgo + q * vstep + (unsigned)(kt + 2) * 128u));
       }
-#pragma unroll
-      for (int e = 0; e < 16; ++e) { S[e] = __builtin_amdgcn_exp2f(S[e]); lsum += S[e]; }
-      bf16x8 pf[2];
-#pragma unroll
-      for (int s = 0; s < 2; ++s) {
-        u32x4 pk = {pack2(S[8 * s], S[8 * s + 1]), pack2(S[8 * s + 2], S[8 * s + 3]), pack2(S[8 * s + 4], S[8 * s + 5]), pack2(S[8 * s + 6], S[8 * s + 7])};
-        pf[s] = __builtin_bit_cast(bf16x8, pk);
-      }
-#pragma unroll
-      for (int bk = 0; bk < NV; ++bk)
-#pragma unroll
-        for (int s = 0; s < 2; ++s) {
-          const bf16x8 vf = *(const bf16x8*)(cur + voff + 32 * bk * TROW + 64 * sb + 32 * s);
-          O[bk] = MFMA(vf, pf[s], O[bk]);
-        }
-    }
+    }
+    __syncthreads();
     if (kt + 1 < nt) {
-      char* nxt = smem + ((kt + 1) & 1) * ABUF;
-#pragma unroll
-      for (int q = 0; q < 2; ++q) *(u32x4*)(nxt + soff + q * 32 * TROW) = rk[q];
-#pragma unroll
-      for (int q = 0; q < NV; ++q) *(u32x4*)(nxt + 64 * TROW + soff + q * 32 * TROW) = rv[q];
-    }
-    __syncthreads();
-  }
+      bf16x8 kf[4];
+#pragma unroll
+      for (int t = 0; t < 4; ++t) kf[t] = *(const bf16x8*)(nxt + koff + 32 * t);
+#pragma unroll
+      for (int e = 0; e < 16; ++e) S0[e] = 0.f;
+#pragma unroll
+      for (int t = 0; t < 4; ++t) S0 = MFMA(kf[t], qf[t], S0);
+    }
+    softmax_step(S1, l0, l1, pf);
+#pragma unroll
+    for (int bk = 0; bk < NV; ++bk)
+#pragma unroll
+      for (int s = 0; s < 2; ++s) O[bk] = MFMA(vf1[bk][s], pf[s], O[bk]);
+  }
+  lsum = l0 + l1;
+  __syncthreads();
 }
 
 DI void load_q(bf16x8 (&qf)[4], const bf16_t* __restrict__ qp  , int h) {
@@ -446,20 +566,21 @@
   for (int t = 0; t < 4; ++t) qf[t] = *(const bf16x8*)(qp + 16 * t + 8 * h);
 }
 
-DI void diff_unit(const Params& p, int l, int b, int hh, int qrow0, int nkeys, char* smem) {
-  const int tid = get_tid(), lane = tid & 63, w = tid >> 6, r = lane & 31, h = lane >> 5;
-  const float lam = p.consts[l * 4 + 0], negC = p.consts[l * 4 + 1], lam_init = p.consts[l * 4 + 3];
-  const int qrow = qrow0 + 32 * w + r;
-  const bf16_t* Vt = p.DVt + ((size_t)b * 512 + hh * 128) * NKEY;
-  float* st = p.stash + (size_t)blockIdx.x * 16384 + w * 4096 + lane * 64;
-  f32x16 O[4]; float ls; bf16x8 qf[4];
+DI void diff_unit(const Params& p, int l, int b, int hh, int qrow0, int nkeys, int vb, char* smem) {
+  f32x16 O[4]; float ls;
   float sc1 = 0.f;
 #pragma unroll 1
   for (int c = 0; c < 2; ++c) {
-    load_q(qf, p.Pm + (size_t)qrow * PMW + C_DQ + (2 * hh + c) * 64, h);
-    attn_pass<128>(O, ls, qf, p.DK + (size_t)b * NKEY * 512 + (2 * hh + c) * 64, 512, Vt, nkeys, negC, smem);
+    {
+      const int tid = (get_tid() & 255), lane = tid & 63, w = tid >> 6, r = lane & 31, h = lane >> 5;
+      bf16x8 qf[4];
+      load_q(qf, p.Pm + (size_t)(qrow0 + 32 * w + r) * PMW + C_DQ + (2 * hh + c) * 64, h);
+      attn_pass<128>(O, ls, qf, p.DK + (size_t)b * NKEY * 512 + (2 * hh + c) * 64, 512, p.DVt + ((size_t)b * 512 + hh * 128) * NKEY, nkeys, smem);
+    }
     ls += __shfl_xor(ls, 32);
     if (c == 0) {
+      const int tid = (get_tid() & 255);
+      float* st = p.stash + (size_t)vb * 16384 + tid * 64;
       const float inv = 1.f / ls;
 #pragma unroll
       for (int bk = 0; bk < 4; ++bk)
@@ -468,8 +589,10 @@
           const f32x4 v4 = {O[bk][4 * g4] * inv, O[bk][4 * g4 + 1] * inv, O[bk][4 * g4 + 2] * inv, O[bk][4 * g4 + 3] * inv};
           *(f32x4*)(st + bk * 16 + g4 * 4) = v4;
         }
-    } else sc1 = -lam / ls;
-  }
+    } else sc1 = -p.consts[l * 4 + 0] / ls;
+  }
+  const int tid = (get_tid() & 255), lane = tid & 63, w = tid >> 6, r = lane & 31, h = lane >> 5;
+  const float* st = p.stash + (size_t)vb * 16384 + tid * 64;
   float ss = 0.f;
 #pragma unroll
   for (int bk = 0; bk < 4; ++bk)
@@ -480,9 +603,9 @@
       for (int e = 0; e < 4; ++e) { const float v = s4[e] + sc1 * O[bk][4 * g4 + e]; O[bk][4 * g4 + e] = v; ss += v * v; }
     }
   ss += __shfl_xor(ss, 32);
-  const float rs = __builtin_amdgcn_rsqf(ss * (1.f / 128.f) + 1e-6f) * (1.f - lam_init);
+  const float rs = __builtin_amdgcn_rsqf(ss * (1.f / 128.f) + 1e-6f) * (1.f - p.consts[l * 4 + 3]);
   const float* sub = opaque(p.dsub + l * 128);
-  bf16_t* zrow = p.Pm + (size_t)qrow * PMW + C_ZD + hh * 128;
+  bf16_t* zrow = p.Pm + (size_t)(qrow0 + 32 * w + r) * PMW + C_ZD + hh * 128;
 #pragma unroll
   for (int bk = 0; bk < 4; ++bk)
 #pragma unroll
@@ -499,12 +622,11 @@
 }
 
 DI void gqa_unit(const Params& p, int l, int b, int qh, int qrow0, int nkeys, char* smem) {
-  const int tid = get_tid(), lane = tid & 63, w = tid >> 6, r = lane & 31, h = lane >> 5;
-  const float negC = p.consts[l * 4 + 2];
+  const int tid = (get_tid() & 255), lane = tid & 63, w = tid >> 6, r = lane & 31, h = lane >> 5;
   const int qrow = qrow0 + 32 * w + r, kvh = qh >> 2;
   f32x16 O[2]; float ls; bf16x8 qf[4];
   load_q(qf, p.Pm + (size_t)qrow * PMW + C_GQ + qh * 64, h);
-  attn_pass<64>(O, ls, qf, p.GK + (size_t)b * NKEY * 128 + kvh * 64, 128, p.GVt + ((size_t)b * 128 + kvh * 64) * NKEY, nkeys, negC, smem);
+  attn_pass<64>(O, ls, qf, p.GK + (size_t)b * NKEY * 128 + kvh * 64, 128, p.GVt + ((size_t)b * 128 + kvh * 64) * NKEY, nkeys, smem);
   ls += __shfl_xor(ls, 32);
   const float inv = 1.f / ls;
   bf16_t* zrow = p.Pm + (size_t)qrow * PMW + C_ZG + qh * 64;
@@ -522,7 +644,7 @@
 }
 
 DI void pool_unit(const Params& p, int l, int mt, int g, char* smem) {
-  const int tid = get_tid(), lane = tid & 63, w = tid >> 6, wm = w >> 1, wn = w & 1, r = lane & 31, h = lane >> 5;
+  const int tid = (get_tid() & 255), lane = tid & 63, w = tid >> 6, wm = w >> 1, wn = w & 1, r = lane & 31, h = lane >> 5;
   const int row0 = mt * 128;
   int seq0, n, t0;
   if (mt < 256) { seq0 = (mt >> 6) * 8192; n = 8192; t0 = (mt & 63) * 128; }
@@ -550,7 +672,7 @@
     *(u32x4*)(smem + (ch >> 3) * (2 * TILEB) + TILEB + tok * TROW + (ch & 7) * 16) = wv;
   }
   __syncthreads();
-  f32x16 acc[2][2]; zero_acc(acc);
+  f32x16 acc[2][2]; zero_acc22(acc);
   const int aoff = (64 * wm + r) * TROW + 16 * h;
   const int boff = TILEB + (64 * wn + r) * TROW + 16 * h;
 #pragma unroll
@@ -583,22 +705,23 @@
     }
 }
 
-DI void phase3(const Params& p, int l, char* smem) {
+DI void phase3(const Params& p, int l, char* smem_all) {
+  const int grp = get_tid() >> 8;
+  char* smem = smem_all + grp * GRP_SMEM;
   const int nCtxD = l == 0 ? 32 : 0, nCtxG = l == 0 ? 64 : 0, nPool = (l == 0 ? 264 : 256) * 4;
   const int e1 = 1024, e2 = e1 + 2048, e3 = e2 + nCtxD, e4 = e3 + nCtxG, e5 = e4 + nPool;
-  for (int i = blockIdx.x; i < e5; i += gridDim.x) {
-    if (i < e1) {
-      const int x = i & 7, j = i >> 3, bh = x + 8 * (j >> 6), qb = j & 63;
-      diff_unit(p, l, bh >> 2, bh & 3, (bh >> 2) * 8192 + qb * 128, NKEY, smem);
-    } else if (i < e2) {
-      const int i2 = i - e1, x = i2 & 7, j = i2 >> 3, b = x >> 1, qh = (x & 1) * 4 + (j >> 6), qb = j & 63;
-      gqa_unit(p, l, b, qh, b * 8192 + qb * 128, NKEY, smem);
-    } else if (i < e3) {
-      const int i3 = i - e2, b = i3 >> 3, hh = (i3 >> 1) & 3, qb = i3 & 1;
-      diff_unit(p, l, b, hh, NLAT + b * 256 + qb * 128, 256, smem);
+  for (int k = blockIdx.x; 16 * (k >> 3) < e5; k += gridDim.x) {
+    const int i = (k & 7) + 16 * (k >> 3) + 8 * grp;
+    if (i < e1 || (i >= e2 && i < e3)) {
+      int b, hh, qrow0, nk;
+      if (i < e1) { const int x = i & 7, j = i >> 3, bh = x + 8 * (j >> 6), qb = j & 63; b = bh >> 2; hh = bh & 3; qrow0 = b * 8192 + qb * 128; nk = NKEY; }
+      else { const int i3 = i - e2; b = i3 >> 3; hh = (i3 >> 1) & 3; qrow0 = NLAT + b * 256 + (i3 & 1) * 128; nk = 256; }
+      diff_unit(p, l, b, hh, qrow0, nk, blockIdx.x * 2 + grp, smem);
     } else if (i < e4) {
-      const int i4 = i - e3, b = i4 >> 4, qh = (i4 >> 1) & 7, qb = i4 & 1;
-      gqa_unit(p, l, b, qh, NLAT + b * 256 + qb * 128, 256, smem);
+      int b, qh, qrow0, nk;
+      if (i < e2) { const int i2 = i - e1, x = i2 & 7, j = i2 >> 3, qb = j & 63; b = x >> 1; qh = (x & 1) * 4 + (j >> 6); qrow0 = b * 8192 + qb * 128; nk = NKEY; }
+      else { const int i4 = i - e3; b = i4 >> 4; qh = (i4 >> 1) & 7; qrow0 = NLAT + b * 256 + (i4 & 1) * 128; nk = 256; }
+      gqa_unit(p, l, b, qh, qrow0, nk, smem);
     } else {
       const int i5 = i - e4;
       pool_unit(p, l, i5 >> 2, i5 & 3, smem);
@@ -606,89 +729,119 @@
   }
 }
 
-DI void phase4(const Params& p, int l, char* smem) {
-  const int tid = get_tid(), lane = tid & 63, w = tid >> 6, wm = w >> 1, wn = w & 1, r = lane & 31, h = lane >> 5;
-  const bf16_t* W = p.WinT + (size_t)l * 7424 * 1024;
-  TileWalk tw; tw.init(l == 0 ? 264 : 256, 8);
-  int mt, pn;
-  while (tw.next(mt, pn)) {
-    const int row0 = mt * 128, n0 = pn * 128;
-    unsigned* gs = p.gsc + ((size_t)blockIdx.x * 256 + tid) * 96;
-#pragma unroll 1
-    for (int i = 0; i < 3; ++i) {
-      f32x16 acc[2][2]; zero_acc(acc);
-      gemm_kloop<false>(acc, p.h + (size_t)row0 * 1024, 1024, W + (size_t)(4352 + i * 1024 + n0) * 1024, 1024, 1024, smem);
-#pragma unroll
-      for (int a = 0; a < 2; ++a)
-#pragma unroll
-        for (int c = 0; c < 2; ++c)
-#pragma unroll
-          for (int e4 = 0; e4 < 2; ++e4) {
-            u32x4 g4v;
-#pragma unroll
-            for (int e = 0; e < 4; ++e) g4v[e] = pack2(fast_sigmoid(acc[a][c][8 * e4 + 2 * e]), fast_sigmoid(acc[a][c][8 * e4 + 2 * e + 1]));
-            *(u32x4*)(gs + i * 32 + (a * 2 + c) * 8 + e4 * 4) = g4v;
+struct Sched4 {
+  TileWalk tw; const char* h; const char* W; const char* Pm; const char* Wb;
+  DI bool next(int i, g8::Unit& u) const {
+    const int ti = i / 6, s = i - 6 * ti, i3 = s >> 1;
+    int mt, pn2;
+    if (!tw.at(ti, mt, pn2)) return false;
+    if ((s & 1) == 0) {
+      u.A = h + (size_t)mt * 256 * 2048; u.lda2 = 2048; u.B = W + (size_t)(4352 + i3 * 1024 + pn2 * 256) * 2048; u.ldb2 = 2048; u.nt = 16; u.kind = 0;
+    } else {
+      const int zc = i3 == 0 ? C_ZP : (i3 == 1 ? C_ZD : C_ZG);
+      u.A = Pm + ((size_t)mt * 256 * PMW + zc) * 2; u.lda2 = PMW * 2; u.B = Wb + (size_t)(i3 * 1024 + pn2 * 256) * 1024; u.ldb2 = 1024; u.nt = 8; u.kind = 1;
+    }
+    u.i0 = mt; u.i1 = pn2; u.i2 = i3;
+    return true;
+  }
+};
+struct Epi4 {
+  const Params& p; unsigned* gs;
+  DI void operator()(const f32x4 (&acc)[2][2][4][2], const g8::Unit& u, int wr, int wc, int fr, int fq) const {
+    if (u.kind == 0) {
+#pragma unroll
+      for (int ai = 0; ai < 2; ++ai)
+#pragma unroll
+        for (int bj = 0; bj < 2; ++bj) {
+#pragma unroll
+          for (int m = 0; m < 4; ++m) {
+            const f32x4 a0 = acc[ai][bj][m][0], a1 = acc[ai][bj][m][1];
+            u32x4 g = {pack2(fast_sigmoid(a0[0]), fast_sigmoid(a0[1])), pack2(fast_sigmoid(a0[2]), fast_sigmoid(a0[3])),
+                       pack2(fast_sigmoid(a1[0]), fast_sigmoid(a1[1])), pack2(fast_sigmoid(a1[2]), fast_sigmoid(a1[3]))};
+            *(u32x4*)(gs + ((ai * 2 + bj) * 4 + m) * 4) = g;
           }
-    }
-    f32x16 yacc[2][2]; zero_acc(yacc);
-#pragma unroll 1
-    for (int i = 0; i < 3; ++i) {
-      f32x16 acc[2][2]; zero_acc(acc);
-      const int zc = i == 0 ? C_ZP : (i == 1 ? C_ZD : C_ZG);
-      gemm_kloop<false>(acc, p.Pm + (size_t)row0 * PMW + zc, PMW, p.WbT + ((size_t)(l * 3 + i) * 1024 + n0) * 512, 512, 512, smem);
-#pragma unroll
-      for (int a = 0; a < 2; ++a)
-#pragma unroll
-        for (int c = 0; c < 2; ++c) {
-#pragma unroll
-          for (int e4 = 0; e4 < 2; ++e4) {
-            const u32x4 g4v = *(const u32x4*)(gs + i * 32 + (a * 2 + c) * 8 + e4 * 4);
-#pragma unroll
-            for (int e = 0; e < 4; ++e) {
-              yacc[a][c][8 * e4 + 2 * e] += bflo(g4v[e]) * acc[a][c][8 * e4 + 2 * e];
-              yacc[a][c][8 * e4 + 2 * e + 1] += bfhi(g4v[e]) * acc[a][c][8 * e4 + 2 * e + 1];
+          asm volatile("" ::: "memory");
+        }
+    } else {
+      const int i3 = u.i2;
+      bf16_t* dst = p.y + (size_t)(u.i0 * 256 + 64 * wr + fr) * 1024 + u.i1 * 256 + 32 * wc + 4 * fq;
+#pragma unroll
+      for (int ai = 0; ai < 2; ++ai)
+#pragma unroll
+        for (int bj = 0; bj < 2; ++bj) {
+#pragma unroll
+          for (int m = 0; m < 4; ++m) {
+            const u32x4 g = *(const u32x4*)(gs + ((ai * 2 + bj) * 4 + m) * 4);
+            u32x4 y = {0u, 0u, 0u, 0u};
+            if (i3 > 0) y = *(const u32x4*)(gs + 64 + ((ai * 2 + bj) * 4 + m) * 4);
+            const f32x4 a0 = acc[ai][bj][m][0], a1 = acc[ai][bj][m][1];
+            u32x4 o = {pack2(bflo(y[0]) + bflo(g[0]) * a0[0], bfhi(y[0]) + bfhi(g[0]) * a0[1]), pack2(bflo(y[1]) + bflo(g[1]) * a0[2], bfhi(y[1]) + bfhi(g[1]) * a0[3]),
+                       pack2(bflo(y[2]) + bflo(g[2]) * a1[0], bfhi(y[2]) + bfhi(g[2]) * a1[1]), pack2(bflo(y[3]) + bflo(g[3]) * a1[2], bfhi(y[3]) + bfhi(g[3]) * a1[3])};
+            if (i3 < 2) *(u32x4*)(gs + 64 + ((ai * 2 + bj) * 4 + m) * 4) = o;
+            else {
+              bf16_t* d = dst + (size_t)(128 * ai + 16 * m) * 1024 + 128 * bj;
+              u32x2 o0 = {o[0], o[1]}, o1 = {o[2], o[3]};
+              *(u32x2*)(d) = o0; *(u32x2*)(d + 16) = o1;
             }
           }
           asm volatile("" ::: "memory");
         }
     }
-    bf16_t* dst = p.y + (size_t)row0 * 1024 + n0;
-#pragma unroll
-    for (int a = 0; a < 2; ++a)
-#pragma unroll
-      for (int c = 0; c < 2; ++c)
-#pragma unroll
-        for (int e = 0; e < 16; ++e)
-          dst[(size_t)(64 * wm + 32 * a + crow(e, h)) * 1024 + 64 * wn + 32 * c + r] = f2bf(yacc[a][c][e]);
-  }
-}
+  }
+};
+
+DI void phase4(const Params& p, int l, char* smem) {
+  Sched4 S; S.tw.init(l == 0 ? 132 : 128, 4); S.h = (const char*)p.h; S.W = (const char*)(p.WinT + (size_t)l * 7424 * 1024);
+  S.Pm = (const char*)p.Pm; S.Wb = (const char*)(p.WbT + (size_t)l * 3 * 1024 * 512);
+  Epi4 E{p, p.gsc + ((size_t)blockIdx.x * 512 + get_tid()) * 128};
+  g8::gemm_phase<false>(smem, S, E);
+}
+
+struct Sched5 {
+  TileWalk tw; const char* y; const char* Wo;
+  DI bool next(int i, g8::Unit& u) const {
+    int mt, pn2;
+    if (!tw.at(i, mt, pn2)) return false;
+    u.A = y + (size_t)mt * 256 * 2048; u.lda2 = 2048; u.B = Wo + (size_t)pn2 * 256 * 2048; u.ldb2 = 2048; u.nt = 16;
+    u.kind = 0; u.i0 = mt; u.i1 = pn2; u.i2 = 0;
+    return true;
+  }
+};
+struct Epi5 {
+  const Params& p; int l;
+  DI void operator()(const f32x4 (&acc)[2][2][4][2], const g8::Unit& u, int wr, int wc, int fr, int fq) const {
+    const int mt = u.i0, row0 = mt * 256, col0 = u.i1 * 256 + 32 * wc + 4 * fq;
+    const bool isctx = mt >= 128;
+    const float* xlat = l == 0 ? p.x : p.out;
+    const float* src = (isctx ? p.ctx + (size_t)(row0 - NLAT) * 1024 : xlat + (size_t)row0 * 1024) + (size_t)(64 * wr + fr) * 1024 + col0;
+    float* dst = (isctx ? p.xc1 + (size_t)(row0 - NLAT) * 1024 : p.out + (size_t)row0 * 1024) + (size_t)(64 * wr + fr) * 1024 + col0;
+    const float* gate = p.mod + (l * 5 + (isctx ? 4 : (mt >> 5))) * 3072 + 2048 + col0;
+    f32x4 gt[2][2];
+#pragma unroll
+    for (int bj = 0; bj < 2; ++bj)
+#pragma unroll
+      for (int n = 0; n < 2; ++n) gt[bj][n] = *(const f32x4*)(gate + 128 * bj + 16 * n);
+#pragma unroll
+    for (int ai = 0; ai < 2; ++ai)
+#pragma unroll
+      for (int m = 0; m < 4; ++m) {
+#pragma unroll
+        for (int bj = 0; bj < 2; ++bj)
+#pragma unroll
+          for (int n = 0; n < 2; ++n) {
+            const size_t o = (size_t)(128 * ai + 16 * m) * 1024 + 128 * bj + 16 * n;
+            const f32x4 xv = *(const f32x4*)(src + o);
+            *(f32x4*)(dst + o) = xv + gt[bj][n] * acc[ai][bj][m][n];
+          }
+        asm volatile("" ::: "memory");
+      }
+  }
+};
 
 DI void phase5(const Params& p, int l, char* smem) {
-  const int tid = get_tid(), lane = tid & 63, w = tid >> 6, wm = w >> 1, wn = w & 1, r = lane & 31, h = lane >> 5;
-  const float* xlat = l == 0 ? p.x : p.out;
-  TileWalk tw; tw.init(l == 0 ? 264 : 256, 8);
-  int mt, pn;
-  while (tw.next(mt, pn)) {
-    const int row0 = mt * 128, n0 = pn * 128;
-    f32x16 acc[2][2]; zero_acc(acc);
-    gemm_kloop<false>(acc, p.y + (size_t)row0 * 1024, 1024, p.WoT + ((size_t)l * 1024 + n0) * 1024, 1024, 1024, smem);
-    const bool isctx = mt >= 256;
-    const float* src = isctx ? p.ctx + (size_t)(row0 - NLAT) * 1024 : xlat + (size_t)row0 * 1024;
-    float* dst = isctx ? p.xc1 + (size_t)(row0 - NLAT) * 1024 : p.out + (size_t)row0 * 1024;
-    const float* gate = p.mod + (l * 5 + (isctx ? 4 : (mt >> 6))) * 3072 + 2048 + n0;
-#pragma unroll
-    for (int a = 0; a < 2; ++a)
-#pragma unroll
-      for (int c = 0; c < 2; ++c) {
-        const int nn = 64 * wn + 32 * c + r;
-        const float gt = gate[nn];
-#pragma unroll
-        for (int e = 0; e < 16; ++e) {
-          const size_t o = (size_t)(64 * wm + 32 * a + crow(e, h)) * 1024 + n0 + nn;
-          dst[o] = src[o] + gt * acc[a][c][e];
-        }
-      }
-  }
+  Sched5 S; S.tw.init(l == 0 ? 132 : 128, 4); S.y = (const char*)p.y; S.Wo = (const char*)(p.WoT + (size_t)l * 1024 * 1024);
+  Epi5 E{p, l};
+  g8::gemm_phase<false>(smem, S, E);
 }
 
 DI void grid_barrier(unsigned* ctr, unsigned& target) {
@@ -705,7 +858,7 @@
   __syncthreads();
 }
 
-__global__ void __launch_bounds__(256, 2) fwd_kernel(Params p, int ph0, int ph1) {
+__global__ void __launch_bounds__(512, 2) fwd_kernel(Params p, int ph0, int ph1) {
   __shared__ __attribute__((aligned(16))) char smem[SMEM_BYTES];
   cg::grid_group grid = cg::this_grid();
   unsigned bar_target = 0;
@@ -736,8 +889,8 @@
     int dev = 0, cus = 0, per_cu = 0;
     (void)hipGetDevice(&dev);
     (void)hipDeviceGetAttribute(&cus, hipDeviceAttributeMultiprocessorCount, dev);
-    (void)hipOccupancyMaxActiveBlocksPerMultiprocessor(&per_cu, fwd_kernel, 256, 0);
-    if (per_cu > 2) per_cu = 2;
+    (void)hipOccupancyMaxActiveBlocksPerMultiprocessor(&per_cu, fwd_kernel, 512, 0);
+    if (per_cu > 1) per_cu = 1;
     if (per_cu < 1) per_cu = 1;
     grid_blocks = (cus * per_cu) & ~7;
   }
@@ -769,12 +922,12 @@
   p.stash = (float*)p.y;
   if (off > ws_size) { fprintf(stderr, "workspace too small: need %zu have %zu\n", off, ws_size); return; }
 #if MULTI_LAUNCH
-  for (int ph = 0; ph < 11; ++ph) hipLaunchKernelGGL(fwd_kernel, dim3(grid_blocks), dim3(256), 0, stream, p, ph, ph + 1);
+  for (int ph = 0; ph < 11; ++ph) hipLaunchKernelGGL(fwd_kernel, dim3(grid_blocks), dim3(512), 0, stream, p, ph, ph + 1);
 #else
   (void)hipMemsetAsync(p.bar, 0, 256, stream);
   int ph0 = 0, ph1 = 11;
   void* args[] = {&p, &ph0, &ph1};
-  hipError_t e = hipLaunchCooperativeKernel((void*)fwd_kernel, dim3(grid_blocks), dim3(256), args, 0, stream);
+  hipError_t e = hipLaunchCooperativeKernel((void*)fwd_kernel, dim3(grid_blocks), dim3(512), args, 0, stream);
   if (e != hipSuccess) fprintf(stderr, "cooperative launch failed: %s (grid %d)\n", hipGetErrorString(e), grid_blocks);
 #endif
 }
```

New measurement: 6.253 ms. -10.4%, faster.
